# Performance work log

Measured on AMD Instinct MI355X. Metric: run time of the kernel, lower is better.

Reference implementation:

```python
"""One inference step of a one-layer hybrid decoder: Hymba-style parallel head groups
in which multi-head latent attention (DeepSeek-V3 MLA) and a Mamba-2 SSD mixer read the same
pre-normalised input through one combined input projection, each branch multiplied by a SiLU gate
of its own width, outputs concatenated into one output projection, sandwich RMSNorm around the
sub-layer.

Inputs:
  x_prompt    (BATCH, SEQ, D_MODEL)             new sequences, positions 0..SEQ-1
  x_sample    (DEC_BATCH, DEC_SEQ, D_MODEL)     new tokens at positions PAST_LEN..PAST_LEN+DEC_SEQ-1
  cache_ckv   (DEPTH, N_PHYS, PAGE_SIZE, KV_RANK)  paged normalised MLA KV latent
  cache_krope (DEPTH, N_PHYS, PAGE_SIZE, QK_ROPE)  paged rotated decoupled rotary key
  state_conv  (DEPTH, DEC_BATCH, CONV_W-1, CONV_DIM)  last raw x/B/C rows before the causal conv
  state_ssm   (DEPTH, DEC_BATCH, SSD_HEADS, SSD_HEADDIM, D_STATE)  SSD recurrent state
  page_table  (DEC_BATCH, N_PAGES) int32, N_PAGES = PAST_LEN // PAGE_SIZE
  weights, each with a leading DEPTH axis
Returns the tuple
  (y_prompt     (BATCH, SEQ, D_MODEL),
   y_sample     (DEC_BATCH, DEC_SEQ, D_MODEL),
   ckv_prompt   (DEPTH, BATCH, SEQ, KV_RANK),        new latent rows of the prompt tokens
   krope_prompt (DEPTH, BATCH, SEQ, QK_ROPE),
   conv_prompt  (DEPTH, BATCH, CONV_W-1, CONV_DIM),
   ssm_prompt   (DEPTH, BATCH, SSD_HEADS, SSD_HEADDIM, D_STATE),
   ckv_sample   (DEPTH, DEC_BATCH, DEC_SEQ, KV_RANK),  rows to append at positions PAST_LEN..
   krope_sample (DEPTH, DEC_BATCH, DEC_SEQ, QK_ROPE),
   conv_sample  (DEPTH, DEC_BATCH, CONV_W-1, CONV_DIM),
   ssm_sample   (DEPTH, DEC_BATCH, SSD_HEADS, SSD_HEADDIM, D_STATE))
"""
import math
import jax, jax.numpy as jnp
from jax import lax

D_MODEL = 1024
BATCH = 8
SEQ = 2048
DEPTH = 1
DEC_BATCH = 128
DEC_SEQ = 1
PAST_LEN = 8192
PAGE_SIZE = 128

D_MIX = 2 * D_MODEL
D_ATTN = D_MIX // 2
D_SSM = D_MIX - D_ATTN
MLA_HEADS = 8
QK_NOPE = 128
QK_ROPE = 64
V_HEAD = D_ATTN // MLA_HEADS
Q_RANK = 384
KV_RANK = 256
ROPE_THETA = 10000.0
SOFTMAX_SCALE = (QK_NOPE + QK_ROPE) ** -0.5
SSD_HEADDIM = 64
SSD_HEADS = D_SSM // SSD_HEADDIM
SSD_GROUPS = 2
HEADS_PER_GROUP = SSD_HEADS // SSD_GROUPS
D_STATE = 128
CONV_W = 4
CONV_DIM = D_SSM + 2 * SSD_GROUPS * D_STATE
CHUNK = 128
Q_BLOCK = 128
EPS = 1e-6
NEG_BIG = -1e30
SPLIT_POINTS = (Q_RANK,
                Q_RANK + KV_RANK,
                Q_RANK + KV_RANK + QK_ROPE,
                Q_RANK + KV_RANK + QK_ROPE + D_ATTN,
                Q_RANK + KV_RANK + QK_ROPE + D_ATTN + D_SSM,
                Q_RANK + KV_RANK + QK_ROPE + D_ATTN + D_SSM + CONV_DIM)
D_IN_PROJ = SPLIT_POINTS[-1] + SSD_HEADS


def _rmsnorm(x, w):
    xf = x.astype(jnp.float32)
    y = xf * lax.rsqrt(jnp.mean(xf * xf, axis=-1, keepdims=True) + EPS)
    return (y * w.astype(jnp.float32)).astype(x.dtype)


def _rope(x, pos):
    half = QK_ROPE // 2
    inv_freq = ROPE_THETA ** (-jnp.arange(half, dtype=jnp.float32) / half)
    ang = pos.astype(jnp.float32)[:, None] * inv_freq[None, :]
    cos = jnp.cos(ang)[None, :, None, :]
    sin = jnp.sin(ang)[None, :, None, :]
    xf = x.astype(jnp.float32)
    x1, x2 = xf[..., :half], xf[..., half:]
    return jnp.concatenate([x1 * cos - x2 * sin, x1 * sin + x2 * cos], axis=-1).astype(x.dtype)


def _in_projection(x, lw):
    h = _rmsnorm(x, lw['norm_pre'])
    return jnp.split(h @ lw['w_in'], SPLIT_POINTS, axis=-1)


def _mla_qk(q_a, c_raw, kr_raw, pos, lw):
    b, s, _ = q_a.shape
    q = (_rmsnorm(q_a, lw['q_a_norm']) @ lw['w_q_b']).reshape(b, s, MLA_HEADS, QK_NOPE + QK_ROPE)
    q_rope = _rope(q[..., QK_NOPE:], pos)
    q_lat = jnp.einsum('bshn,rhn->bshr', q[..., :QK_NOPE], lw['w_uk'])
    ckv = _rmsnorm(c_raw, lw['kv_a_norm'])
    k_rope = _rope(kr_raw[:, :, None, :], pos)[:, :, 0, :]
    return q_lat, q_rope, ckv, k_rope


def _latent_attention(q_lat, q_rope, ckv, k_rope, q_pos, k_pos):
    sc = (jnp.einsum('bqhr,bkr->bhqk', q_lat, ckv)
          + jnp.einsum('bqhe,bke->bhqk', q_rope, k_rope)).astype(jnp.float32) * SOFTMAX_SCALE
    sc = jnp.where(k_pos[None, None, None, :] <= q_pos[None, None, :, None], sc, NEG_BIG)
    p = jax.nn.softmax(sc, axis=-1).astype(ckv.dtype)
    return jnp.einsum('bhqk,bkr->bqhr', p, ckv)


def _mla_out(o_lat, z_attn, lw):
    b, s = o_lat.shape[:2]
    o = jnp.einsum('bshr,rhv->bshv', o_lat, lw['w_uv']).reshape(b, s, D_ATTN)
    return o * jax.nn.silu(z_attn)


def _causal_conv(xbc, prev, lw):
    s = xbc.shape[1]
    xp = jnp.concatenate([prev.astype(xbc.dtype), xbc], axis=1)
    w = lw['conv_w']
    acc = lw['conv_b'] + xp[:, 0:s, :] * w[0]
    for k in range(1, CONV_W):
        acc = acc + xp[:, k:k + s, :] * w[k]
    return jax.nn.silu(acc), xp[:, -(CONV_W - 1):, :]


def _ssd_pre(xbc_act, dt_raw, lw):
    b, s, _ = xbc_act.shape
    f = xbc_act.astype(jnp.float32)
    xs = f[..., :D_SSM].reshape(b, s, SSD_GROUPS, HEADS_PER_GROUP, SSD_HEADDIM)
    bm = f[..., D_SSM:D_SSM + SSD_GROUPS * D_STATE].reshape(b, s, SSD_GROUPS, D_STATE)
    cm = f[..., D_SSM + SSD_GROUPS * D_STATE:].reshape(b, s, SSD_GROUPS, D_STATE)
    dt = jax.nn.softplus(dt_raw.astype(jnp.float32) + lw['dt_bias'].astype(jnp.float32))
    dt = dt.reshape(b, s, SSD_GROUPS, HEADS_PER_GROUP)
    a = -jnp.exp(lw['a_log'].astype(jnp.float32)).reshape(SSD_GROUPS, HEADS_PER_GROUP)
    return xs, bm, cm, dt, dt * a


def _segsum(x):
    t = x.shape[-1]
    xr = jnp.broadcast_to(x[..., :, None], x.shape + (t,))
    idx = jnp.arange(t)
    cs = jnp.cumsum(jnp.where(idx[:, None] > idx[None, :], xr, 0.0), axis=-2)
    return jnp.where(idx[:, None] >= idx[None, :], cs, -jnp.inf)


def _ssd_chunked(xs, dt, da, bm, cm):
    b, s = xs.shape[:2]
    nc = s // CHUNK
    xdt = (xs * dt[..., None]).reshape(b, nc, CHUNK, SSD_GROUPS, HEADS_PER_GROUP, SSD_HEADDIM)
    a = da.reshape(b, nc, CHUNK, SSD_GROUPS, HEADS_PER_GROUP).transpose(0, 3, 4, 1, 2)
    bc = bm.reshape(b, nc, CHUNK, SSD_GROUPS, D_STATE)
    cc = cm.reshape(b, nc, CHUNK, SSD_GROUPS, D_STATE)
    a_cum = jnp.cumsum(a, axis=-1)
    decay_in = jnp.exp(_segsum(a))
    cb = jnp.einsum('bclgn,bcsgn->bcgls', cc, bc)
    y_diag = jnp.einsum('bcgls,bgjcls,bcsgjp->bclgjp', cb, decay_in, xdt)
    decay_to_end = jnp.exp(a_cum[..., -1:] - a_cum)
    chunk_states = jnp.einsum('bclgn,bgjcl,bclgjp->bcgjpn', bc, decay_to_end, xdt)
    chunk_states = jnp.concatenate([jnp.zeros_like(chunk_states[:, :1]), chunk_states], axis=1)
    decay_chunk = jnp.exp(_segsum(jnp.pad(a_cum[..., -1], ((0, 0), (0, 0), (0, 0), (1, 0)))))
    states = jnp.einsum('bgjzc,bcgjpn->bzgjpn', decay_chunk, chunk_states)
    y_off = jnp.einsum('bclgn,bcgjpn,bgjcl->bclgjp', cc, states[:, :-1], jnp.exp(a_cum))
    y = (y_diag + y_off).reshape(b, s, SSD_GROUPS, HEADS_PER_GROUP, SSD_HEADDIM)
    return y, states[:, -1]


def _ssd_recurrent(xs, dt, da, bm, cm, h0):
    def step(h, inp):
        x_t, dt_t, da_t, b_t, c_t = inp
        h = jnp.exp(da_t)[..., None, None] * h + jnp.einsum('bgjp,bgn->bgjpn', x_t * dt_t[..., None], b_t)
        return h, jnp.einsum('bgjpn,bgn->bgjp', h, c_t)
    seq_major = tuple(jnp.swapaxes(v, 0, 1) for v in (xs, dt, da, bm, cm))
    h, ys = lax.scan(step, h0, seq_major)
    return jnp.swapaxes(ys, 0, 1), h


def _ssd_out(y, xs, z_ssm, lw):
    b, s = y.shape[:2]
    d = lw['d_skip'].astype(jnp.float32).reshape(SSD_GROUPS, HEADS_PER_GROUP)[..., None]
    y = (y + d * xs).reshape(b, s, D_SSM)
    gated = (y * jax.nn.silu(z_ssm.astype(jnp.float32))).reshape(b, s, SSD_GROUPS, D_SSM // SSD_GROUPS)
    out = _rmsnorm(gated, lw['ssm_norm'].reshape(SSD_GROUPS, D_SSM // SSD_GROUPS))
    return out.reshape(b, s, D_SSM).astype(z_ssm.dtype)


def _merge(x, o_attn, y_ssm, lw):
    mix = jnp.concatenate([o_attn, y_ssm], axis=-1)
    return x + _rmsnorm(mix @ lw['w_out'], lw['norm_post'])


def _prompt_layer(x, lw):
    b, s, _ = x.shape
    pos = jnp.arange(s, dtype=jnp.int32)
    q_a, c_raw, kr_raw, z_attn, z_ssm, xbc, dt_raw = _in_projection(x, lw)
    q_lat, q_rope, ckv, k_rope = _mla_qk(q_a, c_raw, kr_raw, pos, lw)
    nb = s // Q_BLOCK
    blocks = (q_lat.reshape(b, nb, Q_BLOCK, MLA_HEADS, KV_RANK).swapaxes(0, 1),
              q_rope.reshape(b, nb, Q_BLOCK, MLA_HEADS, QK_ROPE).swapaxes(0, 1),
              pos.reshape(nb, Q_BLOCK))
    o_lat = lax.map(lambda blk: _latent_attention(blk[0], blk[1], ckv, k_rope, blk[2], pos), blocks)
    o_lat = o_lat.swapaxes(0, 1).reshape(b, s, MLA_HEADS, KV_RANK)
    o_attn = _mla_out(o_lat, z_attn, lw)
    conv_prev = jnp.zeros((b, CONV_W - 1, CONV_DIM), xbc.dtype)
    xbc_act, conv_state = _causal_conv(xbc, conv_prev, lw)
    xs, bm, cm, dt, da = _ssd_pre(xbc_act, dt_raw, lw)
    y, h_final = _ssd_chunked(xs, dt, da, bm, cm)
    y_ssm = _ssd_out(y, xs, z_ssm, lw)
    out = _merge(x, o_attn, y_ssm, lw)
    return out, ckv, k_rope, conv_state, h_final.reshape(b, SSD_HEADS, SSD_HEADDIM, D_STATE)


def _sample_layer(x, cache_ckv, cache_krope, conv_prev, h0, page_table, lw):
    b, s, _ = x.shape
    past = page_table.shape[1] * PAGE_SIZE
    pos = past + jnp.arange(s, dtype=jnp.int32)
    q_a, c_raw, kr_raw, z_attn, z_ssm, xbc, dt_raw = _in_projection(x, lw)
    q_lat, q_rope, ckv, k_rope = _mla_qk(q_a, c_raw, kr_raw, pos, lw)
    ckv_past = cache_ckv[page_table].reshape(b, past, KV_RANK)
    kr_past = cache_krope[page_table].reshape(b, past, QK_ROPE)
    keys_c = jnp.concatenate([ckv_past.astype(ckv.dtype), ckv], axis=1)
    keys_r = jnp.concatenate([kr_past.astype(k_rope.dtype), k_rope], axis=1)
    k_pos = jnp.arange(past + s, dtype=jnp.int32)
    o_lat = _latent_attention(q_lat, q_rope, keys_c, keys_r, pos, k_pos)
    o_attn = _mla_out(o_lat, z_attn, lw)
    xbc_act, conv_state = _causal_conv(xbc, conv_prev, lw)
    xs, bm, cm, dt, da = _ssd_pre(xbc_act, dt_raw, lw)
    h_init = h0.astype(jnp.float32).reshape(b, SSD_GROUPS, HEADS_PER_GROUP, SSD_HEADDIM, D_STATE)
    y, h = _ssd_recurrent(xs, dt, da, bm, cm, h_init)
    y_ssm = _ssd_out(y, xs, z_ssm, lw)
    out = _merge(x, o_attn, y_ssm, lw)
    return out, ckv, k_rope, conv_state, h.reshape(b, SSD_HEADS, SSD_HEADDIM, D_STATE)


def setup_inputs(seed: int = 0) -> dict:
    key = jax.random.key(seed)
    ks = jax.random.split(key, 24)
    f32 = jnp.float32
    n_pages = PAST_LEN // PAGE_SIZE
    n_used = DEC_BATCH * n_pages
    n_phys = n_used + n_used // 4

    def nrm(k, shape, scale):
        return jax.random.normal(k, shape, f32) * scale

    def gain(k, n):
        return 1.0 + 0.05 * jax.random.normal(k, (DEPTH, n), f32)

    page_table = jax.random.permutation(ks[0], n_phys)[:n_used].reshape(DEC_BATCH, n_pages).astype(jnp.int32)
    dt0 = jnp.exp(jax.random.uniform(ks[1], (DEPTH, SSD_HEADS), f32, math.log(1e-3), math.log(1e-1)))
    dt_bias = dt0 + jnp.log(-jnp.expm1(-dt0))
    a_log = jnp.log(jax.random.uniform(ks[2], (DEPTH, SSD_HEADS), f32, 1.0, 16.0))
    return {
        'x_prompt': nrm(ks[3], (BATCH, SEQ, D_MODEL), 1.0),
        'x_sample': nrm(ks[4], (DEC_BATCH, DEC_SEQ, D_MODEL), 1.0),
        'cache_ckv': nrm(ks[5], (DEPTH, n_phys, PAGE_SIZE, KV_RANK), 1.0),
        'cache_krope': nrm(ks[6], (DEPTH, n_phys, PAGE_SIZE, QK_ROPE), 1.0),
        'state_conv': nrm(ks[7], (DEPTH, DEC_BATCH, CONV_W - 1, CONV_DIM), 1.0),
        'state_ssm': nrm(ks[8], (DEPTH, DEC_BATCH, SSD_HEADS, SSD_HEADDIM, D_STATE), 0.1),
        'page_table': page_table,
        'norm_pre': gain(ks[9], D_MODEL),
        'w_in': nrm(ks[10], (DEPTH, D_MODEL, D_IN_PROJ), D_MODEL ** -0.5),
        'q_a_norm': gain(ks[11], Q_RANK),
        'w_q_b': nrm(ks[12], (DEPTH, Q_RANK, MLA_HEADS * (QK_NOPE + QK_ROPE)), Q_RANK ** -0.5),
        'kv_a_norm': gain(ks[13], KV_RANK),
        'w_uk': nrm(ks[14], (DEPTH, KV_RANK, MLA_HEADS, QK_NOPE), KV_RANK ** -0.5),
        'w_uv': nrm(ks[15], (DEPTH, KV_RANK, MLA_HEADS, V_HEAD), KV_RANK ** -0.5),
        'conv_w': nrm(ks[16], (DEPTH, CONV_W, CONV_DIM), CONV_W ** -0.5),
        'conv_b': nrm(ks[17], (DEPTH, CONV_DIM), 0.02),
        'dt_bias': dt_bias,
        'a_log': a_log,
        'd_skip': 1.0 + 0.1 * jax.random.normal(ks[18], (DEPTH, SSD_HEADS), f32),
        'ssm_norm': gain(ks[19], D_SSM),
        'w_out': nrm(ks[20], (DEPTH, D_MIX, D_MODEL), D_MIX ** -0.5),
        'norm_post': gain(ks[21], D_MODEL),
    }


def reference(x_prompt, x_sample, cache_ckv, cache_krope, state_conv, state_ssm, page_table,
              norm_pre, w_in, q_a_norm, w_q_b, kv_a_norm, w_uk, w_uv, conv_w, conv_b,
              dt_bias, a_log, d_skip, ssm_norm, w_out, norm_post):
    y_prompt, y_sample = x_prompt, x_sample
    ckv_p, kr_p, conv_p, ssm_p = [], [], [], []
    ckv_s, kr_s, conv_s, ssm_s = [], [], [], []
    for l in range(DEPTH):
        lw = {'norm_pre': norm_pre[l], 'w_in': w_in[l], 'q_a_norm': q_a_norm[l], 'w_q_b': w_q_b[l],
              'kv_a_norm': kv_a_norm[l], 'w_uk': w_uk[l], 'w_uv': w_uv[l], 'conv_w': conv_w[l],
              'conv_b': conv_b[l], 'dt_bias': dt_bias[l], 'a_log': a_log[l], 'd_skip': d_skip[l],
              'ssm_norm': ssm_norm[l], 'w_out': w_out[l], 'norm_post': norm_post[l]}
        y_prompt, c1, k1, v1, h1 = _prompt_layer(y_prompt, lw)
        y_sample, c2, k2, v2, h2 = _sample_layer(y_sample, cache_ckv[l], cache_krope[l], state_conv[l],
                                                 state_ssm[l], page_table, lw)
        ckv_p.append(c1); kr_p.append(k1); conv_p.append(v1); ssm_p.append(h1)
        ckv_s.append(c2); kr_s.append(k2); conv_s.append(v2); ssm_s.append(h2)
    ckv_prompt, krope_prompt = jnp.stack(ckv_p), jnp.stack(kr_p)
    conv_prompt, ssm_prompt = jnp.stack(conv_p), jnp.stack(ssm_p)
    ckv_sample, krope_sample = jnp.stack(ckv_s), jnp.stack(kr_s)
    conv_sample, ssm_sample = jnp.stack(conv_s), jnp.stack(ssm_s)
    return (y_prompt, y_sample, ckv_prompt, krope_prompt, conv_prompt, ssm_prompt,
            ckv_sample, krope_sample, conv_sample, ssm_sample)
```

## Files before the change

### kernel.hip

```cpp
#include <hip/hip_runtime.h>
#include <cstdint>
#include <cstdio>
#define GAS __attribute__((address_space(1)))
#define LAS __attribute__((address_space(3)))
#define XB_TMO      128
#define XB_XCNT(j)  (256  + 64 * (j))
#define XB_XSUB(j)  (1280 + 64 * (j))
#define XB_XGEN(j)  (2304 + 64 * (j))
#define XB_TOP      3328
#define XB_TOPGEN   3392
#define XCD_BAR_WORDS 3456
#define XB_SPIN_CAP (1u << 24)

__device__ __forceinline__ unsigned xb_ld(unsigned* p)              { return __hip_atomic_load(p, __ATOMIC_RELAXED, __HIP_MEMORY_SCOPE_AGENT); }
__device__ __forceinline__ unsigned xb_add(unsigned* p, unsigned v) { return __hip_atomic_fetch_add(p, v, __ATOMIC_RELAXED, __HIP_MEMORY_SCOPE_AGENT); }
__device__ __forceinline__ unsigned xb_lane() { unsigned l_; asm volatile("v_mbcnt_lo_u32_b32 %0, -1, 0\n\tv_mbcnt_hi_u32_b32 %0, -1, %0" : "=v"(l_)); return l_; }
__device__ __forceinline__ unsigned xb_xcc_id() { return (unsigned)__builtin_amdgcn_s_getreg((3 << 11) | 20) & 0xFu; }
#define XB_SPIN(cond, bar) do { unsigned _sp = 0; while (cond) { __builtin_amdgcn_s_sleep(1); \
    if ((++_sp & 255u) == 0u) { if (xb_ld(&(bar)[XB_TMO])) break; if (_sp > XB_SPIN_CAP) { atomicAdd(&(bar)[XB_TMO], 1u); break; } } } } while (0)

struct XcdBarrier {
    unsigned* bar; unsigned x; unsigned w0;
    volatile LAS unsigned* st;
};

__device__ __forceinline__ XcdBarrier xcd_barrier_post(unsigned* bar, volatile LAS unsigned* st) {
    XcdBarrier b; b.bar = bar; b.x = xb_xcc_id(); b.st = st; b.w0 = (unsigned)(__builtin_amdgcn_readfirstlane(threadIdx.x >> 6) == 0);
    if (threadIdx.x == 0) (void)xb_add(&bar[XB_XCNT(b.x)], 1u);
    return b;
}
__device__ __forceinline__ void xcd_barrier_complete(unsigned* bar, unsigned x, unsigned& nloc, unsigned& nx) {
    const unsigned G = gridDim.x * gridDim.y * gridDim.z;
    unsigned sum, cnt, mine, sp = 0u;
    for (;;) {
        sum = 0u; cnt = 0u; mine = 0u;
#pragma unroll
        for (unsigned j = 0; j < 16; ++j) { const unsigned c = xb_ld(&bar[XB_XCNT(j)]); sum += c; cnt += (c > 0u) ? 1u : 0u; mine = (j == x) ? c : mine; }
        if (sum == G) break;
        __builtin_amdgcn_s_sleep(1);
        if ((++sp & 255u) == 0u) { if (xb_ld(&bar[XB_TMO])) break; if (sp > XB_SPIN_CAP) { atomicAdd(&bar[XB_TMO], 1u); break; } }
    }
    nloc = mine > 0u ? mine : 1u; nx = cnt > 0u ? cnt : 1u;
}

__device__ __forceinline__ void xcd_barrier(const XcdBarrier& b) {
    asm volatile("s_waitcnt vmcnt(0)" ::: "memory");
    __syncthreads();
    if (b.w0 && xb_lane() == 0u) {
        unsigned* bar = b.bar;
        __builtin_amdgcn_s_waitcnt(0);
        unsigned nloc = b.st[0], nx = b.st[1];
        if (nloc == 0u) { xcd_barrier_complete(bar, b.x, nloc, nx); b.st[0] = nloc; b.st[1] = nx; }
        const unsigned old = xb_add(&bar[XB_XSUB(b.x)], 1u);
        const unsigned gen = old / nloc;
        if (old + 1u == (gen + 1u) * nloc) {
            __builtin_amdgcn_fence(__ATOMIC_RELEASE, "agent");
            asm volatile("s_waitcnt vmcnt(0)" ::: "memory");
            const unsigned og = xb_add(&bar[XB_TOP], 1u);
            const unsigned tg = og / nx;
            if (og + 1u == (tg + 1u) * nx) xb_add(&bar[XB_TOPGEN], 1u);
            else XB_SPIN(xb_ld(&bar[XB_TOPGEN]) == tg, bar);
            __builtin_amdgcn_fence(__ATOMIC_ACQUIRE, "agent");
            xb_add(&bar[XB_XGEN(b.x)], 1u);
            asm volatile("s_waitcnt vmcnt(0)" ::: "memory");
        } else {
            XB_SPIN(xb_ld(&bar[XB_XGEN(b.x)]) == gen, bar);
            __builtin_amdgcn_fence(__ATOMIC_ACQUIRE, "agent");
            asm volatile("s_waitcnt vmcnt(0)" ::: "memory");
        }
    }
    __syncthreads();
}
namespace nv {
constexpr int D_MODEL = 1024, BATCH = 8, SEQ = 2048, DEC = 128, PAST = 8192, PAGE = 128, NPAGES = 64;
constexpr int NTOK = BATCH * SEQ, MT = NTOK + DEC;
constexpr int HEADS = 8, NOPE = 128, ROPE = 64, QRANK = 384, KVR = 256, VH = 128, DATTN = 1024, DSSM = 1024, DMIX = 2048;
constexpr int SH = 16, HD = 64, NG = 2, DSTATE = 128, CONVD = 1536, NPROJ = 4304;
constexpr int C_QA = 0, C_CR = 384, C_KR = 640, C_ZA = 704, C_ZS = 1728, C_XBC = 2752, C_DT = 4288;
constexpr float EPS = 1e-6f;
constexpr int QK = KVR + ROPE;

template <bool TRANSB>
__device__ __forceinline__ void gemm_vb(int vb, int t, float* sh, const float* __restrict__ A, const float* __restrict__ B, float* __restrict__ C, int M, int N, int K,
                                        int lda, int ldb, int ldc, long sA, long sB, long sC, int gx, int gy) {
    float (*As)[65] = (float (*)[65])sh; float (*Bs)[65] = (float (*)[65])(sh + 16 * 65);
    const int bx = vb % gx, by = (vb / gx) % gy, bz = vb / (gx * gy);
    A += sA * bz; B += sB * bz; C += sC * bz;
    const int tx = t & 15, ty = t >> 4, m0 = by * 64, n0 = bx * 64;
    float acc[4][4] = {};
    for (int k0 = 0; k0 < K; k0 += 16) {
        for (int i = t; i < 1024; i += 256) { const int mm = i >> 4, kk = i & 15; const int m = m0 + mm; As[kk][mm] = (m < M) ? A[(long)m * lda + k0 + kk] : 0.f; }
        if (TRANSB) { for (int i = t; i < 1024; i += 256) { const int nn = i >> 4, kk = i & 15; const int n = n0 + nn; Bs[kk][nn] = (n < N) ? B[(long)n * ldb + k0 + kk] : 0.f; } }
        else        { for (int i = t; i < 1024; i += 256) { const int kk = i >> 6, nn = i & 63; const int n = n0 + nn; Bs[kk][nn] = (n < N) ? B[(long)(k0 + kk) * ldb + n] : 0.f; } }
        __syncthreads();
#pragma unroll
        for (int kk = 0; kk < 16; ++kk) {
            float a[4], b[4];
#pragma unroll
            for (int i = 0; i < 4; ++i) { a[i] = As[kk][ty * 4 + i]; b[i] = Bs[kk][tx * 4 + i]; }
#pragma unroll
            for (int i = 0; i < 4; ++i)
#pragma unroll
                for (int j = 0; j < 4; ++j) acc[i][j] += a[i] * b[j];
        }
        __syncthreads();
    }
#pragma unroll
    for (int i = 0; i < 4; ++i) { const int m = m0 + ty * 4 + i; if (m >= M) continue;
#pragma unroll
        for (int j = 0; j < 4; ++j) { const int n = n0 + tx * 4 + j; if (n < N) C[(long)m * ldc + n] = acc[i][j]; } }
}
__device__ __forceinline__ float block_sum256(float v, float* sh, int t) {
    for (int o = 32; o > 0; o >>= 1) v += __shfl_xor(v, o);
    __syncthreads();
    if ((t & 63) == 0) sh[t >> 6] = v;
    __syncthreads();
    return sh[0] + sh[1] + sh[2] + sh[3];
}
__device__ __forceinline__ float block_max256(float v, float* sh, int t) {
    for (int o = 32; o > 0; o >>= 1) v = fmaxf(v, __shfl_xor(v, o));
    __syncthreads();
    if ((t & 63) == 0) sh[t >> 6] = v;
    __syncthreads();
    return fmaxf(fmaxf(sh[0], sh[1]), fmaxf(sh[2], sh[3]));
}
__device__ __forceinline__ void rmsnorm_vb(int vb, int t, float* sh, const float* in, long ld_in, const float* w, float* out, long ld_out, float* out2, long ld_out2, int ncols) {
    const float* r = in + (long)vb * ld_in;
    float s = 0.f; for (int c = t; c < ncols; c += 256) { const float v = r[c]; s += v * v; }
    s = block_sum256(s, sh, t);
    const float rstd = 1.0f / sqrtf(s / (float)ncols + EPS);
    for (int c = t; c < ncols; c += 256) { const float v = r[c] * rstd * w[c]; out[(long)vb * ld_out + c] = v; if (out2) out2[(long)vb * ld_out2 + c] = v; }
}
__device__ __forceinline__ float siluf(float v) { return v / (1.0f + expf(-v)); }
__device__ __forceinline__ int tok_pos(int row) { return row < NTOK ? (row % SEQ) : PAST; }
__device__ __forceinline__ void rope_cs(int pos, int j, float& c, float& s) {
    const double inv = exp(-(double)j / 32.0 * log(10000.0)); const double a = (double)pos * inv; c = (float)cos(a); s = (float)sin(a);
}
__device__ __forceinline__ void rope_q_vb(int vb, int t, const float* q192, float* qcat) {
    const int row = vb, h = t >> 5, j = t & 31;
    float c, s; rope_cs(tok_pos(row), j, c, s);
    const float x1 = q192[(long)row * 1536 + h * 192 + 128 + j], x2 = q192[(long)row * 1536 + h * 192 + 160 + j];
    qcat[((long)row * 8 + h) * QK + 256 + j] = x1 * c - x2 * s; qcat[((long)row * 8 + h) * QK + 288 + j] = x1 * s + x2 * c;
}
__device__ __forceinline__ void rope_k_vb(int vb, int t, const float* proj, float* kcat, float* out_p, float* out_s) {
    const int row = vb * 8 + (t >> 5), j = t & 31; if (row >= MT) return;
    float c, s; rope_cs(tok_pos(row), j, c, s);
    const float x1 = proj[(long)row * NPROJ + C_KR + j], x2 = proj[(long)row * NPROJ + C_KR + 32 + j];
    const float a = x1 * c - x2 * s, b = x1 * s + x2 * c;
    kcat[(long)row * QK + 256 + j] = a; kcat[(long)row * QK + 288 + j] = b;
    float* o = row < NTOK ? out_p + (long)row * 64 : out_s + (long)(row - NTOK) * 64; o[j] = a; o[32 + j] = b;
}
__device__ __forceinline__ void qlat_vb(int vb, int t, float* sh, const float* q192, const float* w_uk, float* qcat) {
    float (*qs)[128] = (float (*)[128])sh;
    const int row = vb;
    for (int i = t; i < 1024; i += 256) qs[i >> 7][i & 127] = q192[(long)row * 1536 + (i >> 7) * 192 + (i & 127)];
    __syncthreads();
    const int r = t;
    for (int h = 0; h < 8; ++h) { const float* w = w_uk + ((long)r * 8 + h) * 128; float a = 0.f; for (int n = 0; n < 128; ++n) a += qs[h][n] * w[n]; qcat[((long)row * 8 + h) * QK + r] = a; }
}
__device__ __forceinline__ void softmax_vb(int vb, int t, float* sh, float* S, float scale) {
    const long rowi = vb; const int s = (int)((rowi % (SEQ * 8)) >> 3); float* r = S + rowi * SEQ;
    float m = -3.0e38f; for (int k = t; k <= s; k += 256) m = fmaxf(m, r[k] * scale);
    m = block_max256(m, sh, t);
    float l = 0.f; for (int k = t; k < SEQ; k += 256) { float e = 0.f; if (k <= s) { e = expf(r[k] * scale - m); l += e; } r[k] = e; }
    l = block_sum256(l, sh, t); const float inv = 1.0f / l;
    for (int k = t; k <= s; k += 256) r[k] *= inv;
}
__device__ __forceinline__ void dec_attn_vb(int vb, int t, float* sh, const float* qcat, const float* kcat, const float* cache_ckv, const float* cache_kr, const int* page_table, float* olat, float scale, float* scratch) {
    float* q = sh + 8;
    const int b = vb >> 3, h = vb & 7, row = NTOK + b;
    float* sc = scratch + (long)vb * 8256;
    __syncthreads();
    for (int i = t; i < QK; i += 256) q[i] = qcat[((long)row * 8 + h) * QK + i];
    __syncthreads();
    const int wv = t >> 6, lane = t & 63;
    for (int k = wv; k <= PAST; k += 4) {
        float a = 0.f;
        if (k < PAST) { const long pg = page_table[b * NPAGES + (k >> 7)]; const float* c = cache_ckv + (pg * PAGE + (k & 127)) * KVR; const float* kr = cache_kr + (pg * PAGE + (k & 127)) * ROPE;
            for (int i = lane; i < KVR; i += 64) a += q[i] * c[i]; a += q[256 + lane] * kr[lane]; }
        else { const float* c = kcat + (long)row * QK; for (int i = lane; i < QK; i += 64) a += q[i] * c[i]; }
        for (int o = 32; o > 0; o >>= 1) a += __shfl_xor(a, o);
        if (lane == 0) sc[k] = a * scale;
    }
    __threadfence_block(); __syncthreads();
    float m = -3.0e38f; for (int k = t; k <= PAST; k += 256) m = fmaxf(m, sc[k]);
    m = block_max256(m, sh, t);
    float l = 0.f; for (int k = t; k <= PAST; k += 256) { const float e = expf(sc[k] - m); sc[k] = e; l += e; }
    l = block_sum256(l, sh, t); __threadfence_block(); __syncthreads();
    const int r = t; float o = 0.f;
    for (int k = 0; k < PAST; ++k) { const long pg = page_table[b * NPAGES + (k >> 7)]; o += sc[k] * cache_ckv[(pg * PAGE + (k & 127)) * KVR + r]; }
    o += sc[PAST] * kcat[(long)row * QK + r];
    olat[((long)row * 8 + h) * KVR + r] = o / l;
}
__device__ __forceinline__ void uv_gate_vb(int vb, int t, float* sh, const float* olat, const float* w_uv, const float* proj, float* mix) {
    const int row = vb >> 2, h = (vb & 3) * 2 + (t >> 7), v = t & 127; float* os = sh + (t >> 7) * 256;
    __syncthreads();
    os[v] = olat[((long)row * 8 + h) * KVR + v]; os[v + 128] = olat[((long)row * 8 + h) * KVR + 128 + v];
    __syncthreads();
    float a = 0.f; for (int r = 0; r < 256; ++r) a += os[r] * w_uv[((long)r * 8 + h) * 128 + v];
    mix[(long)row * DMIX + h * 128 + v] = a * siluf(proj[(long)row * NPROJ + C_ZA + h * 128 + v]);
}
__device__ __forceinline__ void conv_vb(int vb, int t, const float* proj, const float* state_conv, const float* conv_w, const float* conv_b, float* xact, float* out_cp, float* out_cs) {
    const int row = vb;
    for (int c = t; c < CONVD; c += 256) {
        float xp[4];
        if (row < NTOK) { const int s = row % SEQ; for (int k = 0; k < 4; ++k) { const int ss = s + k - 3; xp[k] = ss >= 0 ? proj[(long)(row + k - 3) * NPROJ + C_XBC + c] : 0.f; }
            if (s >= SEQ - 3) out_cp[((long)(row / SEQ) * 3 + (s - (SEQ - 3))) * CONVD + c] = xp[3]; }
        else { const int b = row - NTOK; for (int k = 0; k < 3; ++k) xp[k] = state_conv[((long)b * 3 + k) * CONVD + c]; xp[3] = proj[(long)row * NPROJ + C_XBC + c];
            for (int k = 0; k < 3; ++k) out_cs[((long)b * 3 + k) * CONVD + c] = xp[k + 1]; }
        float a = conv_b[c]; for (int k = 0; k < 4; ++k) a += xp[k] * conv_w[k * CONVD + c];
        xact[(long)row * CONVD + c] = siluf(a);
    }
}
__device__ __forceinline__ void ssd_rec_vb(int vb, int t, const float* xact, const float* proj, const float* dt_bias, const float* a_log, const float* h0, float* y, float* hout, int row0_stride, int row_base, int steps) {
    const int seq = vb >> 4, hd = vb & 15, g = hd >> 3, p = t >> 2, nb = (t & 3) * 32;
    float h[32];
    for (int i = 0; i < 32; ++i) h[i] = h0 ? h0[(((long)seq * 16 + hd) * 64 + p) * 128 + nb + i] : 0.f;
    const float A = -expf(a_log[hd]), dtb = dt_bias[hd];
    for (int tt = 0; tt < steps; ++tt) {
        const long row = row_base + (long)seq * row0_stride + tt;
        const float* xr = xact + row * CONVD;
        float dtr = proj[row * NPROJ + C_DT + hd] + dtb; const float dt = dtr > 20.f ? dtr : log1pf(expf(dtr));
        const float dec = expf(dt * A), xd = xr[hd * 64 + p] * dt;
        const float* Bv = xr + 1024 + g * 128 + nb; const float* Cv = xr + 1280 + g * 128 + nb;
        float acc = 0.f;
#pragma unroll
        for (int i = 0; i < 32; ++i) { h[i] = dec * h[i] + xd * Bv[i]; acc += h[i] * Cv[i]; }
        acc += __shfl_xor(acc, 1); acc += __shfl_xor(acc, 2);
        if ((t & 3) == 0) y[row * DSSM + hd * 64 + p] = acc;
    }
    for (int i = 0; i < 32; ++i) hout[(((long)seq * 16 + hd) * 64 + p) * 128 + nb + i] = h[i];
}
__device__ __forceinline__ void ssd_out_vb(int vb, int t, float* sh, const float* y, const float* xact, const float* proj, const float* d_skip, const float* ssm_norm, float* mix) {
    const int row = vb >> 1, g = vb & 1;
    float v[2]; float s = 0.f;
    for (int i = 0; i < 2; ++i) { const int c = g * 512 + t + i * 256; const int hd = c >> 6;
        const float yy = y[(long)row * DSSM + c] + d_skip[hd] * xact[(long)row * CONVD + c];
        v[i] = yy * siluf(proj[(long)row * NPROJ + C_ZS + c]); s += v[i] * v[i]; }
    s = block_sum256(s, sh, t); const float rstd = 1.0f / sqrtf(s / 512.f + EPS);
    for (int i = 0; i < 2; ++i) { const int c = g * 512 + t + i * 256; mix[(long)row * DMIX + 1024 + c] = v[i] * rstd * (ssm_norm ? ssm_norm[c] : 1.f); }
}
__device__ __forceinline__ void final_vb(int vb, int t, float* sh, const float* outp, const float* xp, const float* xs, const float* norm_post, float* yp, float* ys) {
    const int row = vb; const float* r = outp + (long)row * D_MODEL;
    const float* x = row < NTOK ? xp + (long)row * D_MODEL : xs + (long)(row - NTOK) * D_MODEL; float* o = row < NTOK ? yp + (long)row * D_MODEL : ys + (long)(row - NTOK) * D_MODEL;
    float s = 0.f; for (int c = t; c < D_MODEL; c += 256) s += r[c] * r[c];
    s = block_sum256(s, sh, t); const float rstd = 1.0f / sqrtf(s / 1024.f + EPS);
    for (int c = t; c < D_MODEL; c += 256) o[c] = x[c] + r[c] * rstd * norm_post[c];
}
struct Bufs { float *H, *PROJ, *QN, *Q192, *QCAT, *KCAT, *S, *OLAT, *XACT, *Y, *MIX, *OUTP, *DSC; };
__host__ __device__ inline void carve(unsigned char* base, size_t& off, size_t bytes, float** p) { *p = (float*)(base + off); off += (bytes + 255) & ~(size_t)255; }
__host__ __device__ inline void make_bufs(unsigned char* ws, Bufs& B) {
    size_t off = (size_t)1 << 30;
    carve(ws, off, (size_t)MT * 1024 * 4, &B.H); carve(ws, off, (size_t)MT * NPROJ * 4, &B.PROJ); carve(ws, off, (size_t)MT * 384 * 4, &B.QN); carve(ws, off, (size_t)MT * 1536 * 4, &B.Q192);
    carve(ws, off, (size_t)MT * 8 * QK * 4, &B.QCAT); carve(ws, off, (size_t)MT * QK * 4, &B.KCAT); carve(ws, off, (size_t)BATCH * SEQ * 8 * SEQ * 4, &B.S); carve(ws, off, (size_t)MT * 8 * KVR * 4, &B.OLAT);
    carve(ws, off, (size_t)MT * CONVD * 4, &B.XACT); carve(ws, off, (size_t)MT * DSSM * 4, &B.Y); carve(ws, off, (size_t)MT * DMIX * 4, &B.MIX); carve(ws, off, (size_t)MT * 1024 * 4, &B.OUTP);
    carve(ws, off, (size_t)DEC * 8 * 8256 * 4, &B.DSC);
}
}
namespace mk {
using namespace nv;
typedef unsigned short bf16;
typedef unsigned v4u __attribute__((ext_vector_type(4)));
typedef unsigned v2u __attribute__((ext_vector_type(2)));
typedef float f32x4 __attribute__((ext_vector_type(4)));
typedef float f32x2 __attribute__((ext_vector_type(2)));
typedef short bf16x8 __attribute__((ext_vector_type(8)));
constexpr int MP = 16640;
constexpr int N1P = 4352;
#define LDS_WAIT() asm volatile("s_waitcnt lgkmcnt(0)" ::: "memory")
#define VM_WAIT() asm volatile("s_waitcnt vmcnt(0)" ::: "memory")
__device__ __forceinline__ unsigned f2bf(float f) { unsigned u = __builtin_bit_cast(unsigned, f); return (u + 0x7fffu + ((u >> 16) & 1u)) >> 16; }
__device__ __forceinline__ unsigned pk2(float lo, float hi) { return f2bf(lo) | (f2bf(hi) << 16); }
__device__ __forceinline__ float bf2f(unsigned short b) { return __builtin_bit_cast(float, (unsigned)b << 16); }
__device__ __forceinline__ float wave_sum(float v) {
#pragma unroll
    for (int o = 1; o < 64; o <<= 1) v += __shfl_xor(v, o);
    return v;
}
constexpr size_t MiB = 1u << 20;
constexpr size_t WS_WIN = 2 * MiB;
constexpr size_t WS_XN = 16 * MiB;
__device__ __forceinline__ void p0_transpose_item(const float* W, int K, int N, const float* kscale, int ksoff, bf16* WT, int row_off, LAS float* scr, int item, int nblk, int lane) {
    const int kb = item / nblk, nb = item % nblk, k0 = 64 * kb, n0 = 32 * nb;
#pragma unroll 8
    for (int i = 0; i < 32; ++i) { const int kk = 2 * i + (lane >> 5); const int n = n0 + (lane & 31);
        float v = (n < N) ? W[(size_t)(k0 + kk) * N + n] : 0.f; if (kscale && k0 + kk >= ksoff) v *= kscale[k0 + kk - ksoff]; scr[kk * 33 + (lane & 31)] = v; }
    LDS_WAIT(); asm volatile("" ::: "memory");
    const int c = lane & 7;
#pragma unroll
    for (int j = 0; j < 4; ++j) { const int n = (lane >> 3) + 8 * j; const LAS float* s = scr + (8 * c) * 33 + n;
        v4u o; o.x = pk2(s[0 * 33], s[1 * 33]); o.y = pk2(s[2 * 33], s[3 * 33]); o.z = pk2(s[4 * 33], s[5 * 33]); o.w = pk2(s[6 * 33], s[7 * 33]);
        *(GAS v4u*)(WT + (size_t)(row_off + n0 + n) * K + k0 + 8 * c) = o; }
    LDS_WAIT(); asm volatile("" ::: "memory");
}
__device__ __forceinline__ void xn_row(const float* xrow, bf16* orow, int lane) {
    GAS unsigned long long* o8 = (GAS unsigned long long*)orow + lane;
    if (!xrow) {
#pragma unroll
        for (int j = 0; j < 4; ++j) o8[64 * j] = 0ull;
        return; }
    const GAS f32x4* xr = (const GAS f32x4*)xrow + lane;
    f32x4 v[4]; float s = 0.f;
#pragma unroll
    for (int j = 0; j < 4; ++j) { v[j] = xr[64 * j]; s += (v[j].x * v[j].x + v[j].y * v[j].y) + (v[j].z * v[j].z + v[j].w * v[j].w); }
    const float rstd = 1.f / sqrtf(wave_sum(s) * (1.f / 1024.f) + EPS);
#pragma unroll
    for (int j = 0; j < 4; ++j) o8[64 * j] = (unsigned long long)pk2(v[j].x * rstd, v[j].y * rstd) | ((unsigned long long)pk2(v[j].z * rstd, v[j].w * rstd) << 32);
}
}
namespace mk {
constexpr size_t WS_WQ = 12 * MiB;
constexpr size_t WS_TAB = 14 * MiB + 512 * 1024;
constexpr size_t WS_QA = 50 * MiB;
constexpr size_t WS_KB = 64 * MiB;
constexpr size_t WS_DTV = 76 * MiB;
constexpr size_t WS_QB = 80 * MiB;
constexpr size_t WS_XACT = 164 * MiB;
constexpr size_t WS_WOUT = 216 * MiB;
constexpr size_t WS_MIX = 224 * MiB;
constexpr size_t CTL_SSQ2 = 65536 + 131072;
constexpr size_t WS_KRR = 304 * MiB;
constexpr size_t WS_DTR = 296 * MiB;
constexpr size_t WS_XBR = 320 * MiB;
constexpr size_t WS_ZA = 372 * MiB;
constexpr size_t WS_ZS = 408 * MiB;
constexpr size_t CTL_SSQG = 65536 + 3 * 131072;
constexpr size_t CTL_SSQ = 65536;
constexpr float QSCALE = 0.07216878364870322f * 1.4426950408889634f;
__device__ __forceinline__ void tab_item(float* tab, int idx) { const int p = idx >> 5, j = idx & 31; float c, s; rope_cs(p < 2048 ? p : PAST, j, c, s); tab[p * 64 + j] = c; tab[p * 64 + 32 + j] = s; }
__device__ __forceinline__ void wq_item(const float* w_q_b, const float* w_uk, const float* q_a_norm, bf16* WQ, int item, int lane) {
    const int h = item / 320, cc = item % 320;
#pragma unroll 1
    for (int i = 0; i < 6; ++i) { const int k = lane + 64 * i; float a = 0.f;
        if (cc < 256) { const f32x4* wr = (const f32x4*)(w_q_b + (size_t)k * 1536 + h * 192); const f32x4* ur = (const f32x4*)(w_uk + ((size_t)cc * 8 + h) * 128);
#pragma unroll 8
            for (int n = 0; n < 32; ++n) { const f32x4 x = wr[n], y = ur[n]; a += (x.x * y.x + x.y * y.y) + (x.z * y.z + x.w * y.w); } }
        else { const int e = (cc - 256) & 1, j = (cc - 256) >> 1; a = w_q_b[(size_t)k * 1536 + h * 192 + 128 + 32 * e + j]; }
        WQ[(size_t)item * 384 + k] = (bf16)f2bf(a * q_a_norm[k]); }
}
__device__ __forceinline__ float softplusf(float v) { return v > 20.f ? v : log1pf(expf(v)); }
__device__ __forceinline__ float silu_fast(float v) { return v / (1.0f + __expf(-v)); }
__device__ __forceinline__ void p2_row(int row, int lane, const float* KRR, const float* DTR, const bf16* XBR, const float* kv_a_norm, const float* tab, const float* dt_bias, const float* conv_w, const float* conv_b, const float* state_conv,
                                       bf16* KB, float* DTV, bf16* XACT, float* ckv_p, float* ckv_s, float* kr_p, float* kr_s, float* conv_s) {
    const int pidx = row < NTOK ? (row % SEQ) : 2048;
    {
        float* dst = row < NTOK ? ckv_p + (size_t)row * 256 : ckv_s + (size_t)(row - NTOK) * 256;
        const f32x4 v = *(const f32x4*)(dst + 4 * lane); const float ss = wave_sum((v.x * v.x + v.y * v.y) + (v.z * v.z + v.w * v.w));
        const float rstd = 1.0f / sqrtf(ss * (1.f / 256.f) + EPS); const f32x4 w = *(const f32x4*)(kv_a_norm + 4 * lane); const f32x4 o = v * rstd * w;
        *(f32x4*)(dst + 4 * lane) = o;
        v2u pk; pk.x = pk2(o.x, o.y); pk.y = pk2(o.z, o.w); *(v2u*)(KB + (size_t)row * QK + 4 * lane) = pk; }
    if (lane < 32) {
        const float x1 = KRR[(size_t)row * 64 + lane], x2 = KRR[(size_t)row * 64 + 32 + lane], c = tab[pidx * 64 + lane], s = tab[pidx * 64 + 32 + lane];
        const float a = x1 * c - x2 * s, b = x1 * s + x2 * c; float* dst = row < NTOK ? kr_p + (size_t)row * 64 : kr_s + (size_t)(row - NTOK) * 64; dst[lane] = a; dst[32 + lane] = b;
        KB[(size_t)row * QK + 256 + lane] = (bf16)f2bf(a); KB[(size_t)row * QK + 288 + lane] = (bf16)f2bf(b); }
    if (lane < 16) DTV[(size_t)row * 16 + lane] = softplusf(DTR[(size_t)row * 16 + lane] + dt_bias[lane]);
#pragma unroll 1
    for (int i = 0; i < 3; ++i) {
        const int c0 = 8 * lane + 512 * i; float xp[4][8];
        if (row < NTOK) { const int s = row % SEQ;
#pragma unroll
            for (int k = 0; k < 4; ++k) { const bool ok = s + k - 3 >= 0; const v4u w = ok ? *(const v4u*)(XBR + (size_t)(row + k - 3) * CONVD + c0) : (v4u){0u, 0u, 0u, 0u};
                xp[k][0] = bf2f((unsigned short)(w.x & 0xffffu)); xp[k][1] = bf2f((unsigned short)(w.x >> 16)); xp[k][2] = bf2f((unsigned short)(w.y & 0xffffu)); xp[k][3] = bf2f((unsigned short)(w.y >> 16));
                xp[k][4] = bf2f((unsigned short)(w.z & 0xffffu)); xp[k][5] = bf2f((unsigned short)(w.z >> 16)); xp[k][6] = bf2f((unsigned short)(w.w & 0xffffu)); xp[k][7] = bf2f((unsigned short)(w.w >> 16)); } }
        else { const int b = row - NTOK;
#pragma unroll
            for (int k = 0; k < 3; ++k) { const float* src = state_conv + ((size_t)b * 3 + k) * CONVD + c0;
#pragma unroll
                for (int e = 0; e < 8; ++e) xp[k][e] = src[e]; }
            { const v4u w = *(const v4u*)(XBR + (size_t)row * CONVD + c0);
                xp[3][0] = bf2f((unsigned short)(w.x & 0xffffu)); xp[3][1] = bf2f((unsigned short)(w.x >> 16)); xp[3][2] = bf2f((unsigned short)(w.y & 0xffffu)); xp[3][3] = bf2f((unsigned short)(w.y >> 16));
                xp[3][4] = bf2f((unsigned short)(w.z & 0xffffu)); xp[3][5] = bf2f((unsigned short)(w.z >> 16)); xp[3][6] = bf2f((unsigned short)(w.w & 0xffffu)); xp[3][7] = bf2f((unsigned short)(w.w >> 16)); }
#pragma unroll
            for (int k = 0; k < 2; ++k) { float* d = conv_s + ((size_t)b * 3 + k) * CONVD + c0;
#pragma unroll
                for (int e = 0; e < 8; ++e) d[e] = xp[k + 1][e]; } }
        float o[8];
#pragma unroll
        for (int e = 0; e < 8; ++e) { float a = conv_b[c0 + e];
#pragma unroll
            for (int k = 0; k < 4; ++k) a += xp[k][e] * conv_w[k * CONVD + c0 + e];
            o[e] = siluf(a); }
        v4u pk; pk.x = pk2(o[0], o[1]); pk.y = pk2(o[2], o[3]); pk.z = pk2(o[4], o[5]); pk.w = pk2(o[6], o[7]);
        *(v4u*)(XACT + (size_t)row * CONVD + c0) = pk; }
}
}
namespace at {
using namespace mk;
typedef float f32x16 __attribute__((ext_vector_type(16)));
typedef short s16x4 __attribute__((ext_vector_type(4)));
constexpr int KVBUF = 40960, PX_OFF = 3 * KVBUF, PX_PAIR = 32 * 144, MX_OFF = PX_OFF + 4 * PX_PAIR, LB_OFF = MX_OFF + 1024, AT_LDS_END = LB_OFF + 1024;
constexpr size_t WS_WUVF = 292 * MiB;
__device__ __forceinline__ void wuvf_item(const float* w_uv, bf16* WUVF, int item, int lane) {
    const int vt = item & 3, s2 = (item >> 2) & 1, c = (item >> 3) & 3, kh = (item >> 5) & 1, head = item >> 6, vv = lane & 31, h2 = lane >> 5;
    unsigned w[4];
#pragma unroll
    for (int jj = 0; jj < 4; ++jj) { float e[2];
#pragma unroll
        for (int q = 0; q < 2; ++q) { const int j = 2 * jj + q, r = 128 * kh + 32 * c + 16 * s2 + 8 * (j >> 2) + 4 * h2 + (j & 3); e[q] = w_uv[((size_t)r * 8 + head) * 128 + 32 * vt + vv]; }
        w[jj] = pk2(e[0], e[1]); }
    *(v4u*)(WUVF + ((size_t)item * 64 + lane) * 8) = (v4u){w[0], w[1], w[2], w[3]};
}
__device__ __forceinline__ void glds16(const void* gsrc, unsigned lds_dst) { unsigned keep;
    asm volatile("s_mov_b32 %0, m0\n\ts_mov_b32 m0, %2\n\ts_nop 0\n\tglobal_load_lds_dwordx4 %1, off\n\ts_mov_b32 m0, %0" : "=&s"(keep) : "v"(gsrc), "s"(lds_dst) : "memory"); }
typedef float f32x2_t __attribute__((ext_vector_type(2))); typedef __bf16 bf16x2_t __attribute__((ext_vector_type(2)));
__device__ __forceinline__ unsigned cvtpk(float lo, float hi) { f32x2_t v = {lo, hi}; bf16x2_t b = __builtin_convertvector(v, bf16x2_t); return __builtin_bit_cast(unsigned, b); }
__device__ __forceinline__ s16x4 vtr(unsigned addr) { typedef short v4i16_t __attribute__((ext_vector_type(4))); return __builtin_bit_cast(s16x4, __builtin_amdgcn_ds_read_tr16_b64_v4i16((LAS v4i16_t*)(size_t)addr)); }
#define AT_BAR(N) asm volatile("s_waitcnt vmcnt(" #N ") lgkmcnt(0)\n\ts_barrier" ::: "memory")
#define AT_BARL() asm volatile("s_waitcnt lgkmcnt(0)\n\ts_barrier" ::: "memory")

__device__ __forceinline__ void attn_unit(LAS unsigned char* L, const bf16* __restrict__ QB, const bf16* __restrict__ KB, int b, int hg, int j, const bf16* __restrict__ WUVF, const bf16* __restrict__ ZA, bf16* __restrict__ MIX, int wave, int lane) {
    const int pair = wave >> 1, kh = wave & 1, h = hg * 4 + pair;
    const int q0 = 32 * j, NT = (j >> 1) + 1, rowbase = b * SEQ;
    const int ql = lane & 31, hh = lane >> 5;
    const unsigned lds0 = (unsigned)(size_t)L;
    bf16x8 qf[20];
    const bf16* kbase = KB + (size_t)rowbase * QK;
    unsigned soff0, soff4;
    { const int row4 = 4 * wave + (lane >> 4), ch = (lane & 15) ^ (((row4 & 3) << 2) | ((row4 >> 2) & 3));
      soff0 = (unsigned)(row4 * QK + 8 * ch);
      const int rb = wave >> 2, g = wave & 3, row8 = 8 * g + (lane >> 3), ch8 = (lane & 7) ^ ((row8 >> 1) & 7);
      soff4 = (unsigned)((32 * rb + row8) * QK + 256 + 8 * ch8); }
#define AT_DMA(t, bufi) do { const bf16* _s = kbase + (size_t)(t) * 64 * QK; const unsigned _d = lds0 + (bufi) * KVBUF + wave * 1024; \
        _Pragma("unroll") for (int _i = 0; _i < 4; ++_i) glds16(_s + soff0 + (32 * (_i >> 1) * QK + 128 * (_i & 1)), (unsigned)__builtin_amdgcn_readfirstlane(_d + _i * 8192)); \
        glds16(_s + soff4, (unsigned)__builtin_amdgcn_readfirstlane(_d + 32768)); } while (0)
    const unsigned wq = (unsigned)(hh ^ (((ql & 3) << 2) | ((ql >> 2) & 3)));
    const unsigned wr = (unsigned)(hh ^ ((ql >> 1) & 7));
    const unsigned ka = lds0 + (kh * 2) * 8192 + 256 * ql, kr = lds0 + 32768 + kh * 4096 + 128 * ql;
    unsigned vbase[2];
    { const int blk = (lane >> 4) & 1, qq = (lane & 15) >> 2, p = lane & 3, x = 2 * blk + (p >> 1);
#pragma unroll
      for (int t = 0; t < 2; ++t) { const int y = (2 * hh + t) & 3; vbase[t] = lds0 + (unsigned)(2048 * hh + 1024 * t + 256 * qq + 64 * qq + 16 * (x ^ y) + 8 * (p & 1)); } }
    const unsigned pxw = lds0 + PX_OFF + pair * PX_PAIR + ql * 144 + (32 * kh + 4 * hh) * 2;
    const unsigned pxr = lds0 + PX_OFF + pair * PX_PAIR + ql * 144 + 16 * hh;
    LAS float* MX = (LAS float*)(L + MX_OFF) + pair * 64; LAS float* LB = (LAS float*)(L + LB_OFF) + pair * 64;
    f32x16 oacc[4];
#pragma unroll
    for (int c = 0; c < 4; ++c) oacc[c] = (f32x16){};
    float m_ref = 0.f, lsum = 0.f;
    AT_DMA(0, 0); if (NT > 1) AT_DMA(1, 1);
    { const bf16* qp = QB + (size_t)(rowbase + q0 + ql) * 2560 + h * 320 + 8 * hh;
#pragma unroll
      for (int ks = 0; ks < 20; ++ks) qf[ks] = *(const bf16x8*)(qp + 16 * ks);
#pragma unroll
      for (int ks = 0; ks < 20; ++ks) asm volatile("" : "+v"(qf[ks])); }
    int buf = 0;
    for (int t = 0; t < NT; ++t) {
        if (t + 1 < NT) AT_BAR(5); else AT_BAR(0);
        if (t + 2 < NT) { const int nb = buf == 0 ? 2 : buf - 1; AT_DMA(t + 2, nb); }
        const unsigned kvb = (unsigned)buf * KVBUF;
        f32x16 sacc = (f32x16){};
#pragma unroll
        for (int g4 = 0; g4 < 5; ++g4) {
            bf16x8 kf[4];
#pragma unroll
            for (int i = 0; i < 4; ++i) { const int ks = 4 * g4 + i;
                if (ks < 16) kf[i] = *(const LAS bf16x8*)(size_t)(ka + kvb + (ks >> 3) * 8192 + 16 * ((unsigned)(2 * (ks & 7)) ^ wq));
                else kf[i] = *(const LAS bf16x8*)(size_t)(kr + kvb + 16 * ((unsigned)(2 * (ks - 16)) ^ wr)); }
#pragma unroll
            for (int i = 0; i < 4; ++i) sacc = __builtin_amdgcn_mfma_f32_32x32x16_bf16(kf[i], qf[4 * g4 + i], sacc, 0, 0, 0);
            asm volatile("" ::: "memory");
        }
        if (t == NT - 1) {
            const int qg = q0 + ql, kb0 = 64 * t + 32 * kh + 4 * hh;
#pragma unroll
            for (int r = 0; r < 16; ++r) { const int kg = kb0 + (r & 3) + 8 * (r >> 2); if (kg > qg) sacc[r] = -INFINITY; }
        }
        float mx = sacc[0];
#pragma unroll
        for (int r = 1; r < 16; ++r) mx = fmaxf(mx, sacc[r]);
        mx = fmaxf(mx, __shfl_xor(mx, 32));
#pragma unroll
        for (int r = 0; r < 16; ++r) { sacc[r] = __builtin_amdgcn_exp2f(sacc[r] - m_ref); lsum += sacc[r]; }
#pragma unroll
        for (int g = 0; g < 4; ++g) { v2u w; w.x = cvtpk(sacc[4 * g], sacc[4 * g + 1]); w.y = cvtpk(sacc[4 * g + 2], sacc[4 * g + 3]); *(LAS v2u*)(size_t)(pxw + 16 * g) = w; }
        if (hh == 0) MX[kh * 32 + ql] = mx;
        AT_BARL();
        const float mxp = MX[(kh ^ 1) * 32 + ql];
        bf16x8 pf[4];
#pragma unroll
        for (int i = 0; i < 4; ++i) pf[i] = *(const LAS bf16x8*)(size_t)(pxr + 64 * (i >> 1) + 32 * (i & 1));
#pragma unroll
        for (int i = 0; i < 4; ++i) {
            const unsigned vb = kvb + (unsigned)(((i >> 1) * 2 + kh) * 8192 + 4096 * (i & 1));
#pragma unroll
            for (int c = 0; c < 4; ++c) { const s16x4 lo = vtr((vbase[0] + vb) ^ (unsigned)(c << 6)), hi = vtr((vbase[1] + vb) ^ (unsigned)(c << 6));
                const bf16x8 vf = (bf16x8){lo[0], lo[1], lo[2], lo[3], hi[0], hi[1], hi[2], hi[3]};
                oacc[c] = __builtin_amdgcn_mfma_f32_32x32x16_bf16(vf, pf[i], oacc[c], 0, 0, 0); }
            asm volatile("" ::: "memory");
        }
        const float m_new = fmaxf(m_ref, fmaxf(mx, mxp));
        if (__any(m_new != m_ref)) { const float al = __builtin_amdgcn_exp2f(m_ref - m_new); lsum *= al;
#pragma unroll
            for (int c = 0; c < 4; ++c) oacc[c] *= al;
            m_ref = m_new; }
        buf = buf == 2 ? 0 : buf + 1;
    }
    lsum += __shfl_xor(lsum, 32);
    if (hh == 0) LB[kh * 32 + ql] = lsum;
    AT_BARL();
    { int l_; asm volatile("v_mbcnt_lo_u32_b32 %0, -1, 0\n\tv_mbcnt_hi_u32_b32 %0, -1, %0" : "=v"(l_)); lane = l_; }
    const int qe = lane & 31, he = lane >> 5;
    const float inv = 1.0f / (LB[qe] + LB[32 + qe]);
    f32x16 uacc[4];
#pragma unroll
    for (int vt = 0; vt < 4; ++vt) uacc[vt] = (f32x16){};
    { const bf16* wf = WUVF + ((size_t)((h * 2 + kh) * 32) * 64 + lane) * 8;
#pragma unroll
      for (int c = 0; c < 4; ++c)
#pragma unroll
        for (int s2 = 0; s2 < 2; ++s2) {
            v4u ow; ow.x = cvtpk(oacc[c][8 * s2], oacc[c][8 * s2 + 1]); ow.y = cvtpk(oacc[c][8 * s2 + 2], oacc[c][8 * s2 + 3]); ow.z = cvtpk(oacc[c][8 * s2 + 4], oacc[c][8 * s2 + 5]); ow.w = cvtpk(oacc[c][8 * s2 + 6], oacc[c][8 * s2 + 7]);
#pragma unroll
            for (int vt = 0; vt < 4; ++vt) { const bf16x8 af = *(const bf16x8*)(wf + (size_t)(((c * 2 + s2) * 4 + vt) * 64) * 8);
                uacc[vt] = __builtin_amdgcn_mfma_f32_32x32x16_bf16(af, __builtin_bit_cast(bf16x8, ow), uacc[vt], 0, 0, 0); } } }
    { LAS float* xs = (LAS float*)(L) + (pair * 2 + kh) * 2048 + lane; LAS float* xr = (LAS float*)(L) + (pair * 2 + (kh ^ 1)) * 2048 + lane;
      f32x16 keep0, keep1;
      if (kh == 0) { keep0 = uacc[0]; keep1 = uacc[1];
#pragma unroll
          for (int r = 0; r < 16; ++r) { xs[r * 64] = uacc[2][r]; xs[(16 + r) * 64] = uacc[3][r]; } }
      else { keep0 = uacc[2]; keep1 = uacc[3];
#pragma unroll
          for (int r = 0; r < 16; ++r) { xs[r * 64] = uacc[0][r]; xs[(16 + r) * 64] = uacc[1][r]; } }
      AT_BARL();
      const bf16* zr = ZA + (size_t)(rowbase + q0 + qe) * 1024 + h * 128 + 64 * kh + 4 * he;
      bf16* mr = MIX + (size_t)(rowbase + q0 + qe) * DMIX + h * 128 + 64 * kh + 4 * he;
#pragma unroll
      for (int ti = 0; ti < 2; ++ti)
#pragma unroll
        for (int g = 0; g < 4; ++g) { const v2u zw = *(const v2u*)(zr + 32 * ti + 8 * g); const float z[4] = {bf2f((unsigned short)(zw.x & 0xffffu)), bf2f((unsigned short)(zw.x >> 16)), bf2f((unsigned short)(zw.y & 0xffffu)), bf2f((unsigned short)(zw.y >> 16))}; float o[4];
#pragma unroll
            for (int e = 0; e < 4; ++e) { const int r = 4 * g + e; o[e] = ((ti == 0 ? keep0[r] : keep1[r]) + xr[(ti * 16 + r) * 64]) * inv * z[e]; }
            v2u w; w.x = cvtpk(o[0], o[1]); w.y = cvtpk(o[2], o[3]); *(v2u*)(mr + 32 * ti + 8 * g) = w; }
      AT_BARL(); }
#undef AT_DMA
}
__device__ __forceinline__ void attn_phase(LAS unsigned char* L, const bf16* QB, const bf16* KB, const bf16* WUVF, const bf16* ZA, bf16* MIX, int wave, int lane) {
    for (int pi = blockIdx.x; pi < 512; pi += gridDim.x) { const int bh = pi >> 5, jp = pi & 31;
        attn_unit(L, QB, KB, bh >> 1, bh & 1, 63 - jp, WUVF, ZA, MIX, wave, lane);
        attn_unit(L, QB, KB, bh >> 1, bh & 1, jp, WUVF, ZA, MIX, wave, lane); }
    asm volatile("s_waitcnt vmcnt(0) lgkmcnt(0)" ::: "memory");
}
}
namespace dc {
using namespace at;
constexpr int QS_OFF = 2 * KVBUF, QS_ROW = 656, DPX_OFF = QS_OFF + 32 * QS_ROW, DMX_OFF = DPX_OFF + PX_PAIR, DLB_OFF = DMX_OFF + 256, DFLAG_OFF = DLB_OFF + 256;
constexpr size_t WS_PART = 300 * MiB;
constexpr size_t CTL_DCNT = 65536 + 2 * 131072;
constexpr int PREC = 260;
typedef float f32x4n __attribute__((ext_vector_type(4)));
__device__ __forceinline__ f32x4 ldnt(const float* p) { return __builtin_nontemporal_load((const f32x4*)p); }

__device__ __forceinline__ void dec_unit(LAS unsigned char* L, const bf16* __restrict__ QB, const bf16* __restrict__ KB, const float* __restrict__ cache_ckv, const float* __restrict__ cache_kr,
                                         const int* __restrict__ page_table, int b, int split, float* PART, unsigned* DCNT, const float* __restrict__ w_uv, const bf16* __restrict__ ZA, bf16* __restrict__ MIX, int wave, int lane) {
    const int row = NTOK + b, ql = lane & 31, hh = lane >> 5;
    const unsigned lds0 = (unsigned)(size_t)L;
    { const int tid = wave * 64 + lane;
      for (int i = tid; i < 32 * 40; i += 512) { const int r = i / 40, c = i % 40; v4u v = (v4u){0u, 0u, 0u, 0u}; if (r < 8) v = *(const v4u*)(QB + (size_t)row * 2560 + r * 320 + 8 * c);
          *(LAS v4u*)(size_t)(lds0 + QS_OFF + r * QS_ROW + 16 * c) = v; } }
    const int* pt = page_table + b * NPAGES + split * 32;
    constexpr int NT = 64;
    f32x4 sa[10], sb[10];
#define DC_LOAD(dst, t) do { const size_t _pg = (size_t)__builtin_amdgcn_readfirstlane(pt[(t) >> 1]); const size_t _k0 = _pg * PAGE + 64 * ((t) & 1) + 8 * wave; \
        _Pragma("unroll") for (int _i = 0; _i < 8; ++_i) dst[_i] = ldnt(cache_ckv + (_k0 + _i) * KVR + 4 * lane); \
        _Pragma("unroll") for (int _i = 0; _i < 2; ++_i) dst[8 + _i] = ldnt(cache_kr + _k0 * ROPE + 256 * _i + 4 * lane); } while (0)
    const int rbw = wave >> 2;
    unsigned wck;
    { const int ch = lane >> 1; wck = (unsigned)((rbw * 2 + (ch >> 4)) * 8192 + 8 * (lane & 1)); }
#define DC_WRITE(src, bufb) do { \
        _Pragma("unroll") for (int _i = 0; _i < 8; ++_i) { const int _r = (8 * wave + _i) & 31; const unsigned _a = lds0 + (bufb) + wck + 256 * _r + 16 * ((unsigned)((lane >> 1) & 15) ^ (unsigned)(((_r & 3) << 2) | ((_r >> 2) & 3))); \
            v2u _w; _w.x = cvtpk(src[_i].x, src[_i].y); _w.y = cvtpk(src[_i].z, src[_i].w); *(LAS v2u*)(size_t)_a = _w; } \
        _Pragma("unroll") for (int _i = 0; _i < 2; ++_i) { const int _r = (8 * wave + 4 * _i + (lane >> 4)) & 31; const unsigned _a = lds0 + (bufb) + 32768 + rbw * 4096 + 128 * _r + 16 * ((unsigned)((lane & 15) >> 1) ^ (unsigned)((_r >> 1) & 7)) + 8 * (lane & 1); \
            v2u _w; _w.x = cvtpk(src[8 + _i].x, src[8 + _i].y); _w.y = cvtpk(src[8 + _i].z, src[8 + _i].w); *(LAS v2u*)(size_t)_a = _w; } } while (0)
    const int kh = wave & 1;
    const unsigned wq = (unsigned)(hh ^ (((ql & 3) << 2) | ((ql >> 2) & 3))), wr = (unsigned)(hh ^ ((ql >> 1) & 7));
    const unsigned ka = lds0 + (kh * 2) * 8192 + 256 * ql, kr = lds0 + 32768 + kh * 4096 + 128 * ql;
    unsigned vbase[2];
    { const int blk = (lane >> 4) & 1, qq = (lane & 15) >> 2, p = lane & 3, x = 2 * blk + (p >> 1);
#pragma unroll
      for (int t = 0; t < 2; ++t) { const int y = (2 * hh + t) & 3; vbase[t] = lds0 + (unsigned)(2048 * hh + 1024 * t + 256 * qq + 64 * qq + 16 * (x ^ y) + 8 * (p & 1)); } }
    const unsigned qsr = lds0 + QS_OFF + ql * QS_ROW + 16 * hh;
    const unsigned pxw = lds0 + DPX_OFF + ql * 144 + (32 * kh + 4 * hh) * 2, pxr = lds0 + DPX_OFF + ql * 144 + 16 * hh;
    LAS float* MX = (LAS float*)(L + DMX_OFF); LAS float* LB = (LAS float*)(L + DLB_OFF);
    f32x16 oacc = (f32x16){};
    float m_ref = 0.f, lsum = 0.f;
    DC_LOAD(sa, 0); DC_LOAD(sb, 1);
#define DC_TILE(src, t) do { const unsigned kvb = (unsigned)(((t) & 1) * KVBUF); \
        DC_WRITE(src, kvb); \
        if ((t) + 2 < NT) DC_LOAD(src, (t) + 2); \
        AT_BARL(); \
        float mx = 0.f; \
        if (wave < 2) { f32x16 sacc = (f32x16){}; \
            _Pragma("unroll") for (int g4 = 0; g4 < 5; ++g4) { bf16x8 kf[4], qv[4]; \
                _Pragma("unroll") for (int i = 0; i < 4; ++i) { const int ks = 4 * g4 + i; qv[i] = *(const LAS bf16x8*)(size_t)(qsr + 32 * ks); \
                    if (ks < 16) kf[i] = *(const LAS bf16x8*)(size_t)(ka + kvb + (ks >> 3) * 8192 + 16 * ((unsigned)(2 * (ks & 7)) ^ wq)); \
                    else kf[i] = *(const LAS bf16x8*)(size_t)(kr + kvb + 16 * ((unsigned)(2 * (ks - 16)) ^ wr)); } \
                _Pragma("unroll") for (int i = 0; i < 4; ++i) sacc = __builtin_amdgcn_mfma_f32_32x32x16_bf16(kf[i], qv[i], sacc, 0, 0, 0); \
                asm volatile("" ::: "memory"); } \
            mx = sacc[0]; \
            _Pragma("unroll") for (int r = 1; r < 16; ++r) mx = fmaxf(mx, sacc[r]); \
            mx = fmaxf(mx, __shfl_xor(mx, 32)); \
            _Pragma("unroll") for (int r = 0; r < 16; ++r) { sacc[r] = __builtin_amdgcn_exp2f(sacc[r] - m_ref); lsum += sacc[r]; } \
            _Pragma("unroll") for (int g = 0; g < 4; ++g) { v2u w; w.x = cvtpk(sacc[4 * g], sacc[4 * g + 1]); w.y = cvtpk(sacc[4 * g + 2], sacc[4 * g + 3]); *(LAS v2u*)(size_t)(pxw + 16 * g) = w; } \
            if (hh == 0) MX[kh * 32 + ql] = mx; } \
        AT_BARL(); \
        { const float m_new = fmaxf(m_ref, fmaxf(MX[ql], MX[32 + ql])); \
          bf16x8 pf[4]; \
          _Pragma("unroll") for (int i = 0; i < 4; ++i) pf[i] = *(const LAS bf16x8*)(size_t)(pxr + 64 * (i >> 1) + 32 * (i & 1)); \
          _Pragma("unroll") for (int i = 0; i < 4; ++i) { const unsigned vb = kvb + (unsigned)(((i >> 1) * 2 + (wave >> 2)) * 8192 + 4096 * (i & 1)); \
              const s16x4 lo = vtr((vbase[0] + vb) ^ (unsigned)((wave & 3) << 6)), hi = vtr((vbase[1] + vb) ^ (unsigned)((wave & 3) << 6)); \
              const bf16x8 vf = (bf16x8){lo[0], lo[1], lo[2], lo[3], hi[0], hi[1], hi[2], hi[3]}; \
              oacc = __builtin_amdgcn_mfma_f32_32x32x16_bf16(vf, pf[i], oacc, 0, 0, 0); } \
          if (__any(m_new != m_ref)) { const float al = __builtin_amdgcn_exp2f(m_ref - m_new); lsum *= al; oacc *= al; m_ref = m_new; } } \
    } while (0)
#pragma unroll 1
    for (int t = 0; t < NT; t += 2) { DC_TILE(sa, t); DC_TILE(sb, t + 1); }
    lsum += __shfl_xor(lsum, 32);
    if (wave < 2 && hh == 0) LB[kh * 32 + ql] = lsum;
    AT_BARL();
    float* pr = PART + ((size_t)(b * 2 + split) * 8) * PREC;
    if (ql < 8) { float* ph = pr + ql * PREC;
        if (wave == 0 && hh == 0) { ph[0] = m_ref; ph[1] = LB[ql] + LB[32 + ql]; }
#pragma unroll
        for (int g = 0; g < 4; ++g) *(f32x4*)(ph + 4 + 32 * wave + 8 * g + 4 * hh) = (f32x4){oacc[4 * g], oacc[4 * g + 1], oacc[4 * g + 2], oacc[4 * g + 3]}; }
    __threadfence();
    asm volatile("s_waitcnt vmcnt(0) lgkmcnt(0)\n\ts_barrier" ::: "memory");
    LAS unsigned* flag = (LAS unsigned*)(L + DFLAG_OFF);
    if (wave == 0 && lane == 0) { const unsigned old = __hip_atomic_fetch_add(DCNT + b, 1u, __ATOMIC_RELAXED, __HIP_MEMORY_SCOPE_AGENT); *flag = old; }
    AT_BARL();
    const unsigned old = *flag;
    if (old == 1u) {
        __builtin_amdgcn_fence(__ATOMIC_ACQUIRE, "agent");
        const int h = wave;
        const float* p0 = PART + ((size_t)(b * 2 + 0) * 8 + h) * PREC; const float* p1 = PART + ((size_t)(b * 2 + 1) * 8 + h) * PREC;
        const float m0 = __hip_atomic_load(p0, __ATOMIC_RELAXED, __HIP_MEMORY_SCOPE_AGENT), l0 = __hip_atomic_load(p0 + 1, __ATOMIC_RELAXED, __HIP_MEMORY_SCOPE_AGENT);
        const float m1 = __hip_atomic_load(p1, __ATOMIC_RELAXED, __HIP_MEMORY_SCOPE_AGENT), l1 = __hip_atomic_load(p1 + 1, __ATOMIC_RELAXED, __HIP_MEMORY_SCOPE_AGENT);
        const f32x4 o0 = *(const f32x4*)(p0 + 4 + 4 * lane), o1 = *(const f32x4*)(p1 + 4 + 4 * lane);
        const bf16* qrow = QB + (size_t)row * 2560 + h * 320; const bf16* krow = KB + (size_t)row * QK;
        float sn = 0.f;
#pragma unroll
        for (int i = 0; i < 5; ++i) sn += bf2f(qrow[lane + 64 * i]) * bf2f(krow[lane + 64 * i]);
        sn = wave_sum(sn);
        const float m = fmaxf(fmaxf(m0, m1), sn), w0 = __builtin_amdgcn_exp2f(m0 - m), w1 = __builtin_amdgcn_exp2f(m1 - m), wn = __builtin_amdgcn_exp2f(sn - m);
        const float inv = 1.0f / (w0 * l0 + w1 * l1 + wn);
        const v2u kc = *(const v2u*)(krow + 4 * lane);
        const f32x4 cn = (f32x4){bf2f((unsigned short)(kc.x & 0xffffu)), bf2f((unsigned short)(kc.x >> 16)), bf2f((unsigned short)(kc.y & 0xffffu)), bf2f((unsigned short)(kc.y >> 16))};
        *(LAS f32x4*)(size_t)(lds0 + 16 * (h * 64 + lane)) = (o0 * w0 + o1 * w1 + cn * wn) * inv;
        asm volatile("s_waitcnt lgkmcnt(0)" ::: "memory");
        float a0 = 0.f, a1 = 0.f;
#pragma unroll 8
        for (int r = 0; r < 256; ++r) { const float ol = *(const LAS float*)(size_t)(lds0 + 4 * (h * 256 + r)); const f32x2 wv = *(const f32x2*)(w_uv + ((size_t)r * 8 + h) * 128 + 2 * lane); a0 += ol * wv.x; a1 += ol * wv.y; }
        const unsigned zw = *(const unsigned*)(ZA + (size_t)row * 1024 + h * 128 + 2 * lane);
        *(unsigned*)(MIX + (size_t)row * DMIX + h * 128 + 2 * lane) = cvtpk(a0 * bf2f((unsigned short)(zw & 0xffffu)), a1 * bf2f((unsigned short)(zw >> 16)));
    }
    AT_BARL();
#undef DC_LOAD
#undef DC_WRITE
#undef DC_TILE
}
__device__ __forceinline__ void dec_phase(LAS unsigned char* L, const bf16* QB, const bf16* KB, const float* cache_ckv, const float* cache_kr, const int* page_table, unsigned char* ws, const float* w_uv, const bf16* ZA, bf16* MIX, int wave, int lane) {
    for (int u = blockIdx.x; u < 256; u += gridDim.x) dec_unit(L, QB, KB, cache_ckv, cache_kr, page_table, u >> 1, u & 1, (float*)(ws + WS_PART), (unsigned*)(ws + CTL_DCNT), w_uv, ZA, MIX, wave, lane);
}
}
namespace sd {
using namespace at;
constexpr int CI_OFF = 0, BI_OFF = 32768, XT_OFF = 65536, XROW = 272, XE_OFF = XT_OFF + 64 * XROW, SB_OFF = XE_OFF + 64 * XROW, AC_OFF = SB_OFF + 64 * XROW, DT_OFF = AC_OFF + 512, SD_END = DT_OFF + 512;
constexpr float LOG2E = 1.4426950408889634f;

__device__ __forceinline__ void ssd_unit(LAS unsigned char* L, const bf16* __restrict__ XACT, const float* __restrict__ DTV, const float* __restrict__ a_log, const float* __restrict__ d_skip, const bf16* __restrict__ ZS, int b, int hd,
                                         bf16* __restrict__ MIX, float* __restrict__ SSQG, float* __restrict__ HOUT, int wave, int lane) {
    const int g = hd >> 3, ql = lane & 31, hh = lane >> 5, tid = wave * 64 + lane;
    const unsigned lds0 = (unsigned)(size_t)L;
    const int pt = wave >> 2, lt = pt == 0 ? (wave & 3) : 3 - (wave & 3), nt = wave & 3;
    const float A2 = -expf(a_log[hd]) * LOG2E;
    unsigned soffC, soffB;
    { const int row4 = 4 * wave + (lane >> 4), ch = (lane & 15) ^ (((row4 & 3) << 2) | ((row4 >> 2) & 3));
      soffC = (unsigned)(row4 * CONVD + 1280 + g * 128 + 8 * ch); soffB = (unsigned)(row4 * CONVD + 1024 + g * 128 + 8 * ch); }
    const unsigned wq = (unsigned)(hh ^ (((ql & 3) << 2) | ((ql >> 2) & 3)));
    unsigned vbase[2];
    { const int blk = (lane >> 4) & 1, qq = (lane & 15) >> 2, p = lane & 3, x = 2 * blk + (p >> 1);
#pragma unroll
      for (int t = 0; t < 2; ++t) { const int y = (2 * hh + t) & 3; vbase[t] = lds0 + BI_OFF + (unsigned)(2048 * hh + 1024 * t + 256 * qq + 64 * qq + 16 * (x ^ y) + 8 * (p & 1)); } }
    LAS float* AC = (LAS float*)(L + AC_OFF); LAS float* DT = (LAS float*)(L + DT_OFF);
    for (int i = tid; i < 64 * XROW / 16; i += 512) *(LAS v4u*)(size_t)(lds0 + SB_OFF + 16 * i) = (v4u){0u, 0u, 0u, 0u};
    f32x16 sacc = (f32x16){};
#pragma unroll 1
    for (int c = 0; c < 16; ++c) {
        const int r0 = b * SEQ + 128 * c;
        { const bf16* src = XACT + (size_t)r0 * CONVD;
#pragma unroll
          for (int lb = 0; lb < 4; ++lb) { glds16(src + (size_t)(32 * lb) * CONVD + soffC, (unsigned)__builtin_amdgcn_readfirstlane(lds0 + CI_OFF + lb * 8192 + wave * 1024));
                                           glds16(src + (size_t)(32 * lb) * CONVD + soffB, (unsigned)__builtin_amdgcn_readfirstlane(lds0 + BI_OFF + lb * 8192 + wave * 1024)); } }
        if (wave == 0) {
            const float d0 = DTV[(size_t)(r0 + lane) * 16 + hd], d1 = DTV[(size_t)(r0 + 64 + lane) * 16 + hd];
            float v0 = d0 * A2, v1 = d1 * A2;
#pragma unroll
            for (int o = 1; o < 64; o <<= 1) { const float u0 = __shfl_up(v0, o), u1 = __shfl_up(v1, o); if (lane >= o) { v0 += u0; v1 += u1; } }
            v1 += __shfl(v0, 63);
            AC[lane] = v0; AC[64 + lane] = v1; DT[lane] = d0; DT[64 + lane] = d1;
        }
        AT_BARL();
        { const int s = tid & 127, pg = tid >> 7; const float dts = DT[s], de = dts * __builtin_amdgcn_exp2f(AC[127] - AC[s]);
          const bf16* xs = XACT + (size_t)(r0 + s) * CONVD + hd * 64 + 16 * pg; const v4u xa = *(const v4u*)xs, xb = *(const v4u*)(xs + 8);
          const unsigned xw[8] = {xa.x, xa.y, xa.z, xa.w, xb.x, xb.y, xb.z, xb.w};
#pragma unroll
          for (int e = 0; e < 16; ++e) { const float xv = bf2f((unsigned short)((e & 1) ? (xw[e >> 1] >> 16) : (xw[e >> 1] & 0xffffu)));
              const unsigned a = (unsigned)((16 * pg + e) * XROW + 2 * s);
              *(LAS unsigned short*)(size_t)(lds0 + XT_OFF + a) = (unsigned short)f2bf(xv * dts); *(LAS unsigned short*)(size_t)(lds0 + XE_OFF + a) = (unsigned short)f2bf(xv * de); } }
        asm volatile("s_waitcnt vmcnt(0) lgkmcnt(0)\n\ts_barrier" ::: "memory");
        bf16x8 cf[8];
#pragma unroll
        for (int kk = 0; kk < 8; ++kk) cf[kk] = *(const LAS bf16x8*)(size_t)(lds0 + CI_OFF + lt * 8192 + 256 * ql + 16 * ((unsigned)(2 * kk) ^ wq));
        f32x16 yacc = (f32x16){};
#pragma unroll
        for (int kk = 0; kk < 8; ++kk) { const bf16x8 af = *(const LAS bf16x8*)(size_t)(lds0 + SB_OFF + (32 * pt + ql) * XROW + 2 * (16 * kk + 8 * hh));
            yacc = __builtin_amdgcn_mfma_f32_32x32x16_bf16(af, cf[kk], yacc, 0, 0, 0); }
        const float acl = AC[32 * lt + ql];
        yacc *= __builtin_amdgcn_exp2f(acl);
        for (int sb = 0; sb <= lt; ++sb) {
            f32x16 gacc = (f32x16){};
#pragma unroll
            for (int kk = 0; kk < 8; ++kk) { const bf16x8 bfr = *(const LAS bf16x8*)(size_t)(lds0 + BI_OFF + sb * 8192 + 256 * ql + 16 * ((unsigned)(2 * kk) ^ wq));
                gacc = __builtin_amdgcn_mfma_f32_32x32x16_bf16(bfr, cf[kk], gacc, 0, 0, 0); }
            const int lidx = 32 * lt + ql;
#pragma unroll
            for (int g4 = 0; g4 < 4; ++g4) { const int s0 = 32 * sb + 8 * g4 + 4 * hh; const f32x4 as = *(const LAS f32x4*)(size_t)(lds0 + AC_OFF + 4 * s0);
#pragma unroll
                for (int e = 0; e < 4; ++e) { const float f = __builtin_amdgcn_exp2f(acl - as[e]); gacc[4 * g4 + e] = (s0 + e <= lidx) ? gacc[4 * g4 + e] * f : 0.f; } }
#pragma unroll
            for (int s2 = 0; s2 < 2; ++s2) {
                v4u gw; gw.x = cvtpk(gacc[8 * s2], gacc[8 * s2 + 1]); gw.y = cvtpk(gacc[8 * s2 + 2], gacc[8 * s2 + 3]); gw.z = cvtpk(gacc[8 * s2 + 4], gacc[8 * s2 + 5]); gw.w = cvtpk(gacc[8 * s2 + 6], gacc[8 * s2 + 7]);
                const unsigned xa = lds0 + XT_OFF + (unsigned)((32 * pt + ql) * XROW + 2 * (32 * sb + 16 * s2 + 4 * hh));
                const v2u x0 = *(const LAS v2u*)(size_t)xa, x1 = *(const LAS v2u*)(size_t)(xa + 16);
                const v4u xf = (v4u){x0.x, x0.y, x1.x, x1.y};
                yacc = __builtin_amdgcn_mfma_f32_32x32x16_bf16(__builtin_bit_cast(bf16x8, xf), __builtin_bit_cast(bf16x8, gw), yacc, 0, 0, 0); }
        }
        { int le; asm volatile("v_mbcnt_lo_u32_b32 %0, -1, 0\n\tv_mbcnt_hi_u32_b32 %0, -1, %0" : "=v"(le));
          const int qe = le & 31, he = le >> 5; const size_t rowg = (size_t)(r0 + 32 * lt + qe); const int c0 = hd * 64 + 32 * pt + 4 * he;
          const bf16* xp = XACT + rowg * CONVD + c0; const bf16* zp = ZS + rowg * 1024 + c0; bf16* mp = MIX + rowg * DMIX + 1024 + c0;
          const float dsk = d_skip[hd]; float ss = 0.f;
#pragma unroll
          for (int g4 = 0; g4 < 4; ++g4) { const v2u xw = *(const v2u*)(xp + 8 * g4); const v2u zw = *(const v2u*)(zp + 8 * g4); const float z[4] = {bf2f((unsigned short)(zw.x & 0xffffu)), bf2f((unsigned short)(zw.x >> 16)), bf2f((unsigned short)(zw.y & 0xffffu)), bf2f((unsigned short)(zw.y >> 16))};
              const float xv[4] = {bf2f((unsigned short)(xw.x & 0xffffu)), bf2f((unsigned short)(xw.x >> 16)), bf2f((unsigned short)(xw.y & 0xffffu)), bf2f((unsigned short)(xw.y >> 16))}; float o[4];
#pragma unroll
              for (int e = 0; e < 4; ++e) { o[e] = (yacc[4 * g4 + e] + dsk * xv[e]) * z[e]; ss += o[e] * o[e]; }
              v2u w; w.x = cvtpk(o[0], o[1]); w.y = cvtpk(o[2], o[3]); *(v2u*)(mp + 8 * g4) = w; }
          ss += __shfl_xor(ss, 32);
          if (he == 0) atomicAdd(SSQG + rowg * 2 + g, ss); }
        sacc *= __builtin_amdgcn_exp2f(AC[127]);
#pragma unroll
        for (int kk = 0; kk < 8; ++kk) { const bf16x8 af = *(const LAS bf16x8*)(size_t)(lds0 + XE_OFF + (32 * pt + ql) * XROW + 2 * (16 * kk + 8 * hh));
            const unsigned vb = (unsigned)((kk >> 1) * 8192 + 4096 * (kk & 1));
            const s16x4 lo = vtr((vbase[0] + vb) ^ (unsigned)(nt << 6)), hi = vtr((vbase[1] + vb) ^ (unsigned)(nt << 6));
            const bf16x8 bfr = (bf16x8){lo[0], lo[1], lo[2], lo[3], hi[0], hi[1], hi[2], hi[3]};
            sacc = __builtin_amdgcn_mfma_f32_32x32x16_bf16(af, bfr, sacc, 0, 0, 0); }
        AT_BARL();
        if (c < 15) {
#pragma unroll
            for (int r = 0; r < 16; ++r) { const int p = 32 * pt + (r & 3) + 8 * (r >> 2) + 4 * hh;
                *(LAS unsigned short*)(size_t)(lds0 + SB_OFF + p * XROW + 2 * (32 * nt + ql)) = (unsigned short)f2bf(sacc[r]); }
        }
    }
    { float* hp = HOUT + ((size_t)(b * 16 + hd) * 64) * 128 + 32 * nt + ql;
#pragma unroll
      for (int r = 0; r < 16; ++r) hp[(size_t)(32 * pt + (r & 3) + 8 * (r >> 2) + 4 * hh) * 128] = sacc[r]; }
    AT_BARL();
}
__device__ __forceinline__ void ssd_phase(LAS unsigned char* L, const bf16* XACT, const float* DTV, const float* a_log, const float* d_skip, const bf16* ZS, bf16* MIX, float* SSQG, float* HOUT, int wave, int lane) {
    for (int u = blockIdx.x; u < 128; u += gridDim.x) ssd_unit(L, XACT, DTV, a_log, d_skip, ZS, u >> 4, u & 15, MIX, SSQG, HOUT, wave, lane);
    asm volatile("s_waitcnt vmcnt(0) lgkmcnt(0)" ::: "memory");
}
__device__ __forceinline__ void ssd_dec_unit(LAS unsigned char* L, const bf16* __restrict__ XACT, const float* __restrict__ DTV, const float* __restrict__ a_log, const float* __restrict__ d_skip, const bf16* __restrict__ ZS,
                                             const float* __restrict__ h0, int b, int g, bf16* __restrict__ MIX, float* __restrict__ HOUT, int wave, int lane) {
    const int hd = g * 8 + wave, row = NTOK + b, n4 = lane & 31, pr = lane >> 5;
    const bf16* xr = XACT + (size_t)row * CONVD;
    const float dt = DTV[(size_t)row * 16 + hd], dec = expf(-expf(a_log[hd]) * dt);
    const v2u bw = *(const v2u*)(xr + 1024 + g * 128 + 4 * n4), cw = *(const v2u*)(xr + 1280 + g * 128 + 4 * n4);
    const f32x4 Bv = (f32x4){bf2f((unsigned short)(bw.x & 0xffffu)), bf2f((unsigned short)(bw.x >> 16)), bf2f((unsigned short)(bw.y & 0xffffu)), bf2f((unsigned short)(bw.y >> 16))};
    const f32x4 Cv = (f32x4){bf2f((unsigned short)(cw.x & 0xffffu)), bf2f((unsigned short)(cw.x >> 16)), bf2f((unsigned short)(cw.y & 0xffffu)), bf2f((unsigned short)(cw.y >> 16))};
    const float* hin = h0 + ((size_t)(b * 16 + hd) * 64) * 128 + 4 * n4; float* hout = HOUT + ((size_t)(b * 16 + hd) * 64) * 128 + 4 * n4;
    LAS float* GY = (LAS float*)L + wave * 64;
    const float dsk = d_skip[hd];
#pragma unroll 4
    for (int i = 0; i < 32; ++i) { const int p = 2 * i + pr; const float xv = bf2f(xr[hd * 64 + p]);
        f32x4 h = __builtin_nontemporal_load((const f32x4*)(hin + (size_t)p * 128)); h = h * dec + Bv * (xv * dt);
        __builtin_nontemporal_store(h, (f32x4*)(hout + (size_t)p * 128));
        float y = (h.x * Cv.x + h.y * Cv.y) + (h.z * Cv.z + h.w * Cv.w);
#pragma unroll
        for (int o = 1; o < 32; o <<= 1) y += __shfl_xor(y, o);
        if (n4 == 0) GY[p] = (y + dsk * xv) * bf2f(ZS[(size_t)row * 1024 + hd * 64 + p]); }
    AT_BARL();
    { LAS float* G = (LAS float*)L; const int tid = wave * 64 + lane; const float v = G[tid]; float ss = wave_sum(v * v);
      LAS float* RS = (LAS float*)L + 512; if (lane == 0) RS[wave] = ss;
      AT_BARL();
      float tot = 0.f;
#pragma unroll
      for (int w = 0; w < 8; ++w) tot += RS[w];
      const float rstd = 1.0f / sqrtf(tot * (1.f / 512.f) + EPS);
      MIX[(size_t)row * DMIX + 1024 + g * 512 + tid] = (bf16)f2bf(v * rstd); }
    AT_BARL();
}
__device__ __forceinline__ void ssd_dec_phase(LAS unsigned char* L, const bf16* XACT, const float* DTV, const float* a_log, const float* d_skip, const bf16* ZS, const float* h0, bf16* MIX, float* HOUT, int wave, int lane) {
    for (int u = blockIdx.x; u < 256; u += gridDim.x) ssd_dec_unit(L, XACT, DTV, a_log, d_skip, ZS, h0, u >> 1, u & 1, MIX, HOUT, wave, lane);
    asm volatile("s_waitcnt vmcnt(0) lgkmcnt(0)" ::: "memory");
}
__device__ __forceinline__ void ssd_norm_rows(bf16* MIX, const float* SSQG, int gw, int NGW, int lane) {
    for (int m = gw; m < NTOK; m += NGW) { const float r0 = 1.0f / sqrtf(SSQG[2 * m] * (1.f / 512.f) + EPS), r1 = 1.0f / sqrtf(SSQG[2 * m + 1] * (1.f / 512.f) + EPS);
        v4u* p = (v4u*)(MIX + (size_t)m * DMIX + 1024) + lane;
#pragma unroll
        for (int j = 0; j < 2; ++j) { v4u w = p[64 * j]; const float rs = j ? r1 : r0; unsigned* wp = (unsigned*)&w;
#pragma unroll
            for (int e = 0; e < 4; ++e) wp[e] = pk2(bf2f((unsigned short)(wp[e] & 0xffffu)) * rs, bf2f((unsigned short)(wp[e] >> 16)) * rs);
            p[64 * j] = w; } }
}
}
namespace pg8 {
#define PG8_LAS __attribute__((address_space(3)))
typedef unsigned short bf16_t;
typedef short bf16x8 __attribute__((ext_vector_type(8)));
typedef float f32x4 __attribute__((ext_vector_type(4)));
typedef unsigned u32x4 __attribute__((ext_vector_type(4)));
constexpr int BM = 256, BK = 64, HALF = 128, HTB = HALF * BK * 2  , STAGE_BYTES = 8 * HTB, NXCD = 8, WGM = 8;

__host__ __device__ __forceinline__ int lds_byte(int r, int c) { const int st = (r >> 4) * 2 + (c >> 5), rr = r & 15, cc = c & 31, ob = rr * 64 + cc * 2; return st * 1024 + (ob ^ (((ob >> 9) & 1) << 5)); }
__host__ __device__ __forceinline__ void stage_rc(int b, int& R, int& C) { const int st = b / 1024, sb = b % 1024, swz = sb ^ (((sb >> 9) & 1) << 5); R = (st >> 1) * 16 + swz / 64; C = (st & 1) * 32 + (swz % 64) / 2; }
__host__ __device__ __forceinline__ int perm32(int rho) { const int n = rho >> 4, i = rho & 15; return 8 * (i >> 2) + 4 * n + (i & 3); }

struct Unit { int pm, pn; };
struct Gemm { const bf16_t* A; const bf16_t* Bt; int M, N, K; };

struct StaticOrder {
    int nM, nN, nwg, G, c;
    __host__ __device__ void init(int M, int N, int G_, int c_) { nM = M / BM; nN = N / BM; nwg = nM * nN; G = G_; c = c_; }
    __host__ __device__ bool next(int i, Unit& u) const {
        const long L = (long)i * G + c; if (L >= nwg) return false;
        int wgid = (int)L; { const int q = nwg / NXCD, r = nwg % NXCD, xcd = wgid % NXCD, off = wgid / NXCD; wgid = (xcd < r ? xcd * (q + 1) : r * (q + 1) + (xcd - r) * q) + off; }
        const int nig = WGM * nN, gid = wgid / nig, fm = gid * WGM, gsz = (nM - fm) < WGM ? (nM - fm) : WGM;
        u.pm = fm + ((wgid % nig) % gsz); u.pn = (wgid % nig) / gsz; return true;
    }
    __device__ __forceinline__ void a_ready(const Unit&) const {}
    __device__ __forceinline__ void done(const Unit&) const {}
};

__device__ __forceinline__ unsigned cvt_pk_bf16(float lo, float hi) { unsigned r; asm volatile("v_cvt_pk_bf16_f32 %0, %1, %2" : "=v"(r) : "v"(lo), "v"(hi)); return r; }
typedef float f32x2 __attribute__((ext_vector_type(2)));
template <class Epi, class Sched, bool ALIGN_EPI = false, bool SP2 = false>
__device__ __forceinline__ void gemm_phase(PG8_LAS unsigned char* lds, const Gemm g, const Sched& S, const Epi& E, int wid_in) {
    int lane; asm volatile("v_mbcnt_lo_u32_b32 %0, -1, 0\n\tv_mbcnt_hi_u32_b32 %0, -1, %0" : "=v"(lane));
    const int wid = wid_in, tid = wid * 64 + lane, wr = wid >> 2, wc = wid & 3, fr = lane & 15, fq = lane >> 4;
    const int K = g.K, nt = K / BK;
    unsigned voffA[2], voffB[2];
#pragma unroll
    for (int i = 0; i < 2; ++i) { int R, C; stage_rc(tid * 16 + i * 8192, R, C); const int Rb = Epi::PERM ? ((R & ~31) + perm32(R & 31)) : R;
        voffA[i] = (unsigned)(R * K + C) * 2u; voffB[i] = (unsigned)(Rb * K + C) * 2u; }
    const size_t kstep = (size_t)(BK * 2);
    const size_t hstep = (size_t)HALF * K * 2;
    const size_t tstep = 2 * hstep;
    const unsigned ldsw = (unsigned)wid * 1024u;
    const int aoff = lds_byte(wr * 64 + fr, fq * 8), boff = lds_byte(wc * 32 + fr, fq * 8);
#define PG8_SA(b, h) (((b) * 2 + (h)) * HTB)
#define PG8_SB(b, h) ((4 + (b) * 2 + (h)) * HTB)
#define PG8_STAGE(bufoff, gbase, voff) do { _Pragma("unroll") for (int _i = 0; _i < 2; ++_i) { unsigned _vo = (voff)[_i]; asm volatile("" : "+v"(_vo));   \
        __builtin_amdgcn_global_load_lds((const unsigned*)((const char*)(gbase) + _vo), (PG8_LAS unsigned*)(lds + (bufoff) + ldsw + _i * 8192), 16, 0, 0); } } while (0)
#define PG8_LDA(dst, b, h) do { _Pragma("unroll") for (int m = 0; m < 4; ++m) _Pragma("unroll") for (int k = 0; k < 2; ++k) dst[m][k] = *(const PG8_LAS bf16x8*)(lds + PG8_SA(b, h) + aoff + m * 2048 + k * 1024); } while (0)
#define PG8_LDB(dst, b, h) do { _Pragma("unroll") for (int n = 0; n < 2; ++n) _Pragma("unroll") for (int k = 0; k < 2; ++k) dst[n][k] = *(const PG8_LAS bf16x8*)(lds + PG8_SB(b, h) + boff + n * 2048 + k * 1024); } while (0)
#define PG8_MMA(ai, bj, At, Bt) do { __builtin_amdgcn_s_setprio(1); _Pragma("unroll") for (int m = 0; m < 4; ++m) _Pragma("unroll") for (int n = 0; n < 2; ++n) _Pragma("unroll") for (int k = 0; k < 2; ++k) \
        acc[ai][bj][m][n] = __builtin_amdgcn_mfma_f32_16x16x32_bf16(Bt[n][k], At[m][k], acc[ai][bj][m][n], 0, 0, 0); __builtin_amdgcn_s_setprio(0); } while (0)
#define PG8_WAIT_V(n) asm volatile("s_waitcnt vmcnt(" #n ")" ::: "memory")
#define PG8_WAIT_L(n) asm volatile("s_waitcnt lgkmcnt(" #n ")" ::: "memory")
#define PG8_BAR __builtin_amdgcn_s_barrier()
#define PG8_SCHED __builtin_amdgcn_sched_barrier(0)
    Unit cur, nxt; int ui = 0;
    if (!S.next(0, cur)) return;
    f32x4 acc[2][2][4][2];
#pragma unroll
    for (int a = 0; a < 2; ++a)
#pragma unroll
        for (int b = 0; b < 2; ++b)
#pragma unroll
            for (int m = 0; m < 4; ++m)
#pragma unroll
                for (int n = 0; n < 2; ++n) acc[a][b][m][n] = (f32x4){0.f, 0.f, 0.f, 0.f};
    bf16x8 At[4][2], B0[2][2], B1[2][2];
    const char* cA = (const char*)g.A + (size_t)cur.pm * tstep; const char* cB = (const char*)g.Bt + (size_t)cur.pn * tstep;
    S.a_ready(cur);
    if constexpr (SP2) {
        PG8_STAGE(PG8_SB(0, 0), cB, voffB); PG8_STAGE(PG8_SB(0, 1), cB + hstep, voffB); PG8_STAGE(PG8_SA(0, 0), cA, voffA); PG8_STAGE(PG8_SA(0, 1), cA + hstep, voffA);
        if (wr == 1) PG8_BAR;
        PG8_WAIT_V(2); PG8_BAR;
        PG8_STAGE(PG8_SB(1, 0), cB + kstep, voffB); PG8_STAGE(PG8_SA(1, 0), cA + kstep, voffA); PG8_STAGE(PG8_SB(1, 1), cB + hstep + kstep, voffB);
        PG8_WAIT_V(6); PG8_BAR;
    } else {
        PG8_STAGE(PG8_SB(0, 0), cB, voffB); PG8_STAGE(PG8_SA(0, 0), cA, voffA); PG8_STAGE(PG8_SB(0, 1), cB + hstep, voffB); PG8_STAGE(PG8_SA(0, 1), cA + hstep, voffA);
        if (wr == 1) PG8_BAR;
        PG8_WAIT_V(4); PG8_BAR;
        PG8_STAGE(PG8_SB(1, 0), cB + kstep, voffB); PG8_STAGE(PG8_SA(1, 0), cA + kstep, voffA); PG8_STAGE(PG8_SB(1, 1), cB + hstep + kstep, voffB);
        PG8_WAIT_V(6); PG8_BAR;
    }
    for (;;) {
        const bool has_next = S.next(ui + 1, nxt);
        const char* nA = has_next ? (const char*)g.A + (size_t)nxt.pm * tstep : cA; const char* nB = has_next ? (const char*)g.Bt + (size_t)nxt.pn * tstep : cB;
        for (int t = 0; t < nt; t += 2) {
            const bool last = (t == nt - 2);
            const char* a1 = cA + (size_t)(t + 1) * kstep;
            const char* a2 = last ? nA : cA + (size_t)(t + 2) * kstep; const char* b2 = last ? nB : cB + (size_t)(t + 2) * kstep;
            const char* a3 = a2 + kstep; const char* b3 = b2 + kstep;
            if (last && has_next) S.a_ready(nxt);
            if constexpr (SP2) {
            PG8_LDB(B0, 0, 0); PG8_LDB(B1, 0, 1); PG8_SCHED; PG8_LDA(At, 0, 0); PG8_STAGE(PG8_SA(1, 1), a1 + hstep, voffA);
            PG8_WAIT_V(8); PG8_WAIT_L(0); PG8_BAR; PG8_MMA(0, 0, At, B0); PG8_MMA(0, 1, At, B1); PG8_BAR; PG8_SCHED;
            PG8_LDA(At, 0, 1); PG8_STAGE(PG8_SB(0, 0), b2, voffB); PG8_STAGE(PG8_SB(0, 1), b2 + hstep, voffB); PG8_STAGE(PG8_SA(0, 0), a2, voffA);
            PG8_WAIT_V(8); PG8_WAIT_L(0); PG8_BAR; PG8_MMA(1, 0, At, B0); PG8_MMA(1, 1, At, B1); PG8_BAR; PG8_SCHED;
            PG8_LDB(B0, 1, 0); PG8_LDB(B1, 1, 1); PG8_SCHED; PG8_LDA(At, 1, 0); PG8_STAGE(PG8_SA(0, 1), a2 + hstep, voffA);
            PG8_WAIT_V(8); PG8_WAIT_L(0); PG8_BAR; PG8_MMA(0, 0, At, B0); PG8_MMA(0, 1, At, B1); PG8_BAR; PG8_SCHED;
            PG8_LDA(At, 1, 1); PG8_STAGE(PG8_SB(1, 0), b3, voffB); PG8_STAGE(PG8_SB(1, 1), b3 + hstep, voffB); PG8_STAGE(PG8_SA(1, 0), a3, voffA);
            PG8_WAIT_V(8); PG8_WAIT_L(0); PG8_BAR; PG8_MMA(1, 0, At, B0); PG8_MMA(1, 1, At, B1); PG8_BAR; PG8_SCHED;
            } else {
            PG8_LDB(B0, 0, 0); PG8_SCHED; PG8_LDA(At, 0, 0); PG8_STAGE(PG8_SA(1, 1), a1 + hstep, voffA);
            PG8_WAIT_L(8); PG8_BAR; PG8_WAIT_L(0); PG8_MMA(0, 0, At, B0); PG8_BAR; PG8_SCHED;
            PG8_LDB(B1, 0, 1); PG8_STAGE(PG8_SB(0, 0), b2, voffB);
            PG8_BAR; PG8_WAIT_L(0); PG8_MMA(0, 1, At, B1); PG8_BAR;
            PG8_LDA(At, 0, 1); PG8_STAGE(PG8_SA(0, 0), a2, voffA);
            PG8_BAR; PG8_WAIT_L(0); PG8_MMA(1, 0, At, B0); PG8_BAR; PG8_SCHED;
            PG8_STAGE(PG8_SB(0, 1), b2 + hstep, voffB);
            PG8_WAIT_V(6); PG8_BAR; PG8_MMA(1, 1, At, B1); PG8_BAR;
            PG8_LDB(B0, 1, 0); PG8_SCHED; PG8_LDA(At, 1, 0); PG8_STAGE(PG8_SA(0, 1), a2 + hstep, voffA);
            PG8_WAIT_L(8); PG8_BAR; PG8_WAIT_L(0); PG8_MMA(0, 0, At, B0); PG8_BAR; PG8_SCHED;
            PG8_LDB(B1, 1, 1); PG8_STAGE(PG8_SB(1, 0), b3, voffB);
            PG8_BAR; PG8_WAIT_L(0); PG8_MMA(0, 1, At, B1); PG8_BAR;
            PG8_LDA(At, 1, 1); PG8_STAGE(PG8_SA(1, 0), a3, voffA);
            PG8_BAR; PG8_WAIT_L(0); PG8_MMA(1, 0, At, B0); PG8_BAR; PG8_SCHED;
            PG8_STAGE(PG8_SB(1, 1), b3 + hstep, voffB);
            PG8_WAIT_V(6); PG8_BAR; PG8_MMA(1, 1, At, B1); PG8_BAR;
            }
        }
        if constexpr (ALIGN_EPI) { if (wr == 0) PG8_BAR; }
        if constexpr (!Epi::AFTER_DRAIN) { E(acc, cur, wr, wc, fr, fq); S.done(cur); }
        if (!has_next) break;
#pragma unroll
        for (int a = 0; a < 2; ++a)
#pragma unroll
            for (int b = 0; b < 2; ++b)
#pragma unroll
                for (int m = 0; m < 4; ++m)
#pragma unroll
                    for (int n = 0; n < 2; ++n) acc[a][b][m][n] = (f32x4){0.f, 0.f, 0.f, 0.f};
        cur = nxt; cA = nA; cB = nB; ++ui;
        if constexpr (ALIGN_EPI) { if (wr == 1) PG8_BAR; }
    }
    PG8_WAIT_V(0);
    if constexpr (!ALIGN_EPI) { if (wr == 0) PG8_BAR; }
    PG8_BAR;
    if constexpr (Epi::AFTER_DRAIN) { E.fused(acc, cur, wr, wc, fr, fq, lds, wid, lane); S.done(cur); }
#undef PG8_SA
#undef PG8_SB
#undef PG8_STAGE
#undef PG8_LDA
#undef PG8_LDB
#undef PG8_MMA
#undef PG8_WAIT_V
#undef PG8_WAIT_L
#undef PG8_BAR
#undef PG8_SCHED
}
struct EpiF32Clip {
    static constexpr bool PERM = false, AFTER_DRAIN = false;
    float* O; int ldc, Mv, Nv;
    __device__ __forceinline__ void operator()(const f32x4 (&acc)[2][2][4][2], const Unit& u, int wr, int wc, int fr, int fq) const {
        { int l_; asm volatile("v_mbcnt_lo_u32_b32 %0, -1, 0\n\tv_mbcnt_hi_u32_b32 %0, -1, %0" : "=v"(l_)); fr = l_ & 15; fq = l_ >> 4; }
#pragma unroll
        for (int ai = 0; ai < 2; ++ai)
#pragma unroll
            for (int m = 0; m < 4; ++m) { const int row = u.pm * BM + ai * HALF + wr * 64 + m * 16 + fr; if (row >= Mv) continue;
#pragma unroll
                for (int bj = 0; bj < 2; ++bj)
#pragma unroll
                    for (int n = 0; n < 2; ++n) { const int col = u.pn * BM + bj * HALF + wc * 32 + n * 16 + 4 * fq; if (col < Nv) *(f32x4*)(O + (size_t)row * ldc + col) = acc[ai][bj][m][n]; } }
    }
};
struct EpiProj {
    static constexpr bool PERM = false, AFTER_DRAIN = false;
    bf16_t* QA; float* ssq; float* ckv_p; float* ckv_s; float* KR; bf16_t* ZA; bf16_t* ZS; bf16_t* XB; float* conv_p; float* conv_s; float* DT;
    __device__ __forceinline__ void operator()(const f32x4 (&acc)[2][2][4][2], const Unit& u, int wr, int wc, int fr, int fq) const {
        { int l_; asm volatile("v_mbcnt_lo_u32_b32 %0, -1, 0\n\tv_mbcnt_hi_u32_b32 %0, -1, %0" : "=v"(l_)); fr = l_ & 15; fq = l_ >> 4; }
        typedef unsigned u32x2 __attribute__((ext_vector_type(2)));
#pragma unroll
        for (int bj = 0; bj < 2; ++bj) { const int cb = u.pn * BM + bj * HALF + wc * 32;
            const int reg = cb < 384 ? 0 : cb < 640 ? 1 : cb < 704 ? 2 : cb < 1728 ? 3 : cb < 2752 ? 4 : cb < 4288 ? 5 : cb < 4304 ? 6 : 7;
            if (reg == 7) continue;
#pragma unroll
            for (int ai = 0; ai < 2; ++ai)
#pragma unroll
                for (int m = 0; m < 4; ++m) { const int row = u.pm * BM + ai * HALF + wr * 64 + m * 16 + fr; const bool rok = row < 16512; float ss = 0.f;
#pragma unroll
                    for (int n = 0; n < 2; ++n) { const int c = cb + n * 16 + 4 * fq; const f32x4 v = acc[ai][bj][m][n];
                        if (reg == 0) { ss += (v[0] * v[0] + v[1] * v[1]) + (v[2] * v[2] + v[3] * v[3]); if (rok) { u32x2 w; w.x = cvt_pk_bf16(v[0], v[1]); w.y = cvt_pk_bf16(v[2], v[3]); *(u32x2*)(QA + (size_t)row * 384 + c) = w; } }
                        else if (reg == 1) { if (rok) *(f32x4*)((row < 16384 ? ckv_p + (size_t)row * 256 : ckv_s + (size_t)(row - 16384) * 256) + (c - 384)) = v; }
                        else if (reg == 2) { if (rok) *(f32x4*)(KR + (size_t)row * 64 + (c - 640)) = v; }
                        else if (reg == 3 || reg == 4) { if (rok) { f32x4 g;
#pragma unroll
                                for (int e = 0; e < 4; ++e) g[e] = v[e] / (1.0f + __expf(-v[e]));
                                u32x2 w; w.x = cvt_pk_bf16(g[0], g[1]); w.y = cvt_pk_bf16(g[2], g[3]);
                                *(u32x2*)((reg == 3 ? ZA + (size_t)row * 1024 + (c - 704) : ZS + (size_t)row * 1024 + (c - 1728))) = w; } }
                        else if (reg == 5) { if (rok) { u32x2 w; w.x = cvt_pk_bf16(v[0], v[1]); w.y = cvt_pk_bf16(v[2], v[3]); *(u32x2*)(XB + (size_t)row * 1536 + (c - 2752)) = w;
                                if (row >= 16384) *(f32x4*)(conv_s + ((size_t)(row - 16384) * 3 + 2) * 1536 + (c - 2752)) = v;
                                else if ((row & 2047) >= 2045) *(f32x4*)(conv_p + ((size_t)(row >> 11) * 3 + ((row & 2047) - 2045)) * 1536 + (c - 2752)) = v; } }
                        else { if (rok && c < 4304) *(f32x4*)(DT + (size_t)row * 16 + (c - 4288)) = v; } }
                    if (reg == 0) { ss += __shfl_xor(ss, 16); ss += __shfl_xor(ss, 32); if (fq == 0 && rok) atomicAdd(ssq + row, ss); }
                    if (m & 1) asm volatile("" ::: "memory"); } }
    }
};
struct EpiQ {
    static constexpr bool PERM = true, AFTER_DRAIN = false;
    bf16_t* QB; const float* ssq; const float* tab; float qscale; int Mv;
    __device__ __forceinline__ void operator()(const f32x4 (&acc)[2][2][4][2], const Unit& u, int wr, int wc, int fr, int fq) const {
        { int l_; asm volatile("v_mbcnt_lo_u32_b32 %0, -1, 0\n\tv_mbcnt_hi_u32_b32 %0, -1, %0" : "=v"(l_)); fr = l_ & 15; fq = l_ >> 4; }
#pragma unroll
        for (int ai = 0; ai < 2; ++ai)
#pragma unroll
            for (int m = 0; m < 4; ++m) { const int row = u.pm * BM + ai * HALF + wr * 64 + m * 16 + fr; if (row >= Mv) continue;
                const float rs = qscale / sqrtf(ssq[row] * (1.f / 384.f) + 1e-6f); const int pidx = row < 16384 ? (row & 2047) : 2048;
#pragma unroll
                for (int bj = 0; bj < 2; ++bj) { const int cg = u.pn * BM + bj * HALF + wc * 32 + 8 * fq, h = cg / 320, cc = cg - h * 320;
                    const f32x4 v0 = acc[ai][bj][m][0] * rs, v1 = acc[ai][bj][m][1] * rs; bf16_t* dst = QB + (size_t)row * 2560 + h * 320;
                    if (cc < 256) { u32x4 w; w.x = cvt_pk_bf16(v0[0], v0[1]); w.y = cvt_pk_bf16(v0[2], v0[3]); w.z = cvt_pk_bf16(v1[0], v1[1]); w.w = cvt_pk_bf16(v1[2], v1[3]); *(u32x4*)(dst + cc) = w; }
                    else { const int j0 = (cc - 256) >> 1; const f32x4 c4 = *(const f32x4*)(tab + pidx * 64 + j0), s4 = *(const f32x4*)(tab + pidx * 64 + 32 + j0);
                        const float a0 = v0[0] * c4[0] - v0[1] * s4[0], b0 = v0[0] * s4[0] + v0[1] * c4[0], a1 = v0[2] * c4[1] - v0[3] * s4[1], b1 = v0[2] * s4[1] + v0[3] * c4[1];
                        const float a2 = v1[0] * c4[2] - v1[1] * s4[2], b2 = v1[0] * s4[2] + v1[1] * c4[2], a3 = v1[2] * c4[3] - v1[3] * s4[3], b3 = v1[2] * s4[3] + v1[3] * c4[3];
                        typedef unsigned u32x2 __attribute__((ext_vector_type(2)));
                        u32x2 wa, wb; wa.x = cvt_pk_bf16(a0, a1); wa.y = cvt_pk_bf16(a2, a3); wb.x = cvt_pk_bf16(b0, b1); wb.y = cvt_pk_bf16(b2, b3);
                        *(u32x2*)(dst + 256 + j0) = wa; *(u32x2*)(dst + 288 + j0) = wb; } }
                asm volatile("" ::: "memory"); }
    }
};
struct EpiOutSsq {
    static constexpr bool PERM = false, AFTER_DRAIN = false;
    float* O; float* ssq; int ldc, Mv;
    __device__ __forceinline__ void operator()(const f32x4 (&acc)[2][2][4][2], const Unit& u, int wr, int wc, int fr, int fq) const {
        { int l_; asm volatile("v_mbcnt_lo_u32_b32 %0, -1, 0\n\tv_mbcnt_hi_u32_b32 %0, -1, %0" : "=v"(l_)); fr = l_ & 15; fq = l_ >> 4; }
#pragma unroll
        for (int ai = 0; ai < 2; ++ai)
#pragma unroll
            for (int m = 0; m < 4; ++m) { const int row = u.pm * BM + ai * HALF + wr * 64 + m * 16 + fr; float s = 0.f;
#pragma unroll
                for (int bj = 0; bj < 2; ++bj)
#pragma unroll
                    for (int n = 0; n < 2; ++n) { const f32x4 v = acc[ai][bj][m][n]; s += (v[0] * v[0] + v[1] * v[1]) + (v[2] * v[2] + v[3] * v[3]);
                        if (row < Mv) *(f32x4*)(O + (size_t)row * ldc + u.pn * BM + bj * HALF + wc * 32 + n * 16 + 4 * fq) = v; }
                s += __shfl_xor(s, 16); s += __shfl_xor(s, 32);
                if (fq == 0 && row < Mv) atomicAdd(ssq + row, s); }
    }
};
}
constexpr int NWAVES = 8;
constexpr int LDS_BYTES = 147456;
constexpr int LDSCTL_OFF = 143360, MISC_OFF = LDSCTL_OFF + 320;
constexpr size_t WS_CTL = 0, CTL_ZERO_BYTES = 1u << 20;
constexpr int CW_BAR = 4096;
constexpr size_t WS_OUTP = (size_t)448 << 20;
struct Args { const void* in[22]; float* out; unsigned char* ws; int ph_lo, ph_hi; };

__global__ void __launch_bounds__(NWAVES * 64, 2) mega_fwd(Args args) {
    extern __shared__ __attribute__((aligned(16))) unsigned char lds[];
    LAS unsigned char* L = (LAS unsigned char*)lds;
    for (int u = threadIdx.x; u < (LDS_BYTES - LDSCTL_OFF) / 4; u += NWAVES * 64) ((LAS unsigned*)(L + LDSCTL_OFF))[u] = 0u;
    __syncthreads();
    unsigned* ctl = (unsigned*)(args.ws + WS_CTL);
    XcdBarrier bar = xcd_barrier_post(ctl + CW_BAR, (volatile LAS unsigned*)(L + MISC_OFF) + 8);
    const int lo = args.ph_lo, hi = args.ph_hi;
#define IN(k) (lo <= (k) && (k) < hi)
#define SEAM(k) do { if (IN(k) && IN((k) + 1)) xcd_barrier(bar); } while (0)
    using namespace nv;
    const float* x_p = (const float*)args.in[0]; const float* x_s = (const float*)args.in[1]; const float* cache_ckv = (const float*)args.in[2]; const float* cache_kr = (const float*)args.in[3];
    const float* state_conv = (const float*)args.in[4]; const float* state_ssm = (const float*)args.in[5]; const int* page_table = (const int*)args.in[6];
    const float* norm_pre = (const float*)args.in[7]; const float* w_in = (const float*)args.in[8]; const float* q_a_norm = (const float*)args.in[9]; const float* w_q_b = (const float*)args.in[10];
    const float* kv_a_norm = (const float*)args.in[11]; const float* w_uk = (const float*)args.in[12]; const float* w_uv = (const float*)args.in[13]; const float* conv_w = (const float*)args.in[14];
    const float* conv_b = (const float*)args.in[15]; const float* dt_bias = (const float*)args.in[16]; const float* a_log = (const float*)args.in[17]; const float* d_skip = (const float*)args.in[18];
    const float* ssm_norm = (const float*)args.in[19]; const float* w_out = (const float*)args.in[20]; const float* norm_post = (const float*)args.in[21];
    float* out = args.out;
    float* y_p = out; float* y_s = y_p + (size_t)NTOK * 1024; float* ckv_p = y_s + (size_t)DEC * 1024; float* kr_p = ckv_p + (size_t)NTOK * 256; float* conv_p = kr_p + (size_t)NTOK * 64;
    float* ssm_p = conv_p + (size_t)BATCH * 3 * CONVD; float* ckv_s = ssm_p + (size_t)BATCH * 16 * 64 * 128; float* kr_s = ckv_s + (size_t)DEC * 256; float* conv_s = kr_s + (size_t)DEC * 64;
    float* ssm_s = conv_s + (size_t)DEC * 3 * CONVD;
    unsigned char* ws = args.ws;
    mk::bf16* WIN = (mk::bf16*)(ws + mk::WS_WIN); mk::bf16* XN = (mk::bf16*)(ws + mk::WS_XN); mk::bf16* WQ = (mk::bf16*)(ws + mk::WS_WQ); float* TAB = (float*)(ws + mk::WS_TAB);
    mk::bf16* QA = (mk::bf16*)(ws + mk::WS_QA); mk::bf16* KB = (mk::bf16*)(ws + mk::WS_KB); float* DTV = (float*)(ws + mk::WS_DTV); mk::bf16* QB = (mk::bf16*)(ws + mk::WS_QB);
    mk::bf16* XACT = (mk::bf16*)(ws + mk::WS_XACT); mk::bf16* WOUT = (mk::bf16*)(ws + mk::WS_WOUT); mk::bf16* MIXB = (mk::bf16*)(ws + mk::WS_MIX); mk::bf16* WUVF = (mk::bf16*)(ws + at::WS_WUVF);
    float* KRR = (float*)(ws + mk::WS_KRR); float* DTR = (float*)(ws + mk::WS_DTR); mk::bf16* XBR = (mk::bf16*)(ws + mk::WS_XBR); mk::bf16* ZA = (mk::bf16*)(ws + mk::WS_ZA); mk::bf16* ZS = (mk::bf16*)(ws + mk::WS_ZS);
    float* SSQ = (float*)(ws + mk::CTL_SSQ); float* SSQ2 = (float*)(ws + mk::CTL_SSQ2); float* SSQG = (float*)(ws + mk::CTL_SSQG); float* OUTP = (float*)(ws + WS_OUTP);
    const int wave_s = __builtin_amdgcn_readfirstlane(threadIdx.x >> 6);
#define TID() ({ int l_; asm volatile("v_mbcnt_lo_u32_b32 %0, -1, 0\n\tv_mbcnt_hi_u32_b32 %0, -1, %0" : "=v"(l_)); wave_s * 64 + l_; })
    const int gw = blockIdx.x * NWAVES + wave_s, NGW = gridDim.x * NWAVES;

    if (IN(0)) {
        const int lane = TID() & 63; LAS float* scr = (LAS float*)(L + wave_s * 16384);
        for (int it = gw; it < 16 * (mk::N1P / 32); it += NGW) mk::p0_transpose_item(w_in, 1024, NPROJ, norm_pre, 0, WIN, 0, scr, it, mk::N1P / 32, lane);
        for (int it = gw; it < 32 * 32; it += NGW) mk::p0_transpose_item(w_out, 2048, 1024, ssm_norm, 1024, WOUT, 0, scr, it, 32, lane);
        for (int it = gw; it < 512; it += NGW) at::wuvf_item(w_uv, WUVF, it, lane);
        for (int it = gw; it < 2560; it += NGW) mk::wq_item(w_q_b, w_uk, q_a_norm, WQ, it, lane);
        for (int it = blockIdx.x * 512 + TID(); it < 2049 * 32; it += gridDim.x * 512) mk::tab_item(TAB, it);
        for (int m = gw; m < mk::MP; m += NGW) mk::xn_row(m < NTOK ? x_p + (size_t)m * 1024 : (m < MT ? x_s + (size_t)(m - NTOK) * 1024 : nullptr), XN + (size_t)m * 1024, lane);
    }
    SEAM(0);
    if (IN(1)) {
        pg8::Gemm g{(const pg8::bf16_t*)XN, (const pg8::bf16_t*)WIN, mk::MP, mk::N1P, 1024}; pg8::StaticOrder S; S.init(mk::MP, mk::N1P, gridDim.x, (int)blockIdx.x);
        pg8::EpiProj E{(pg8::bf16_t*)QA, SSQ, ckv_p, ckv_s, KRR, (pg8::bf16_t*)ZA, (pg8::bf16_t*)ZS, (pg8::bf16_t*)XBR, conv_p, conv_s, DTR};
        pg8::gemm_phase<pg8::EpiProj, pg8::StaticOrder, true, true>(L, g, S, E, wave_s);
    }
    SEAM(1);
    if (IN(2)) {
        { const int lane = TID() & 63;
          for (int m = gw; m < MT; m += NGW) mk::p2_row(m, lane, KRR, DTR, XBR, kv_a_norm, TAB, dt_bias, conv_w, conv_b, state_conv, KB, DTV, XACT, ckv_p, ckv_s, kr_p, kr_s, conv_s); }
        pg8::Gemm g{(const pg8::bf16_t*)QA, (const pg8::bf16_t*)WQ, mk::MP, 2560, 384}; pg8::StaticOrder S; S.init(mk::MP, 2560, gridDim.x, (int)blockIdx.x);
        pg8::EpiQ E{(pg8::bf16_t*)QB, SSQ, TAB, mk::QSCALE, MT};
        pg8::gemm_phase<pg8::EpiQ, pg8::StaticOrder, true, true>(L, g, S, E, wave_s);
    }
    SEAM(2);
    if (IN(3)) {
        __syncthreads();
        sd::ssd_phase(L, XACT, DTV, a_log, d_skip, ZS, MIXB, SSQG, ssm_p, wave_s, TID() & 63);
        __syncthreads();
        at::attn_phase(L, QB, KB, WUVF, ZA, MIXB, wave_s, TID() & 63);
        __syncthreads();
        dc::dec_phase(L, QB, KB, cache_ckv, cache_kr, page_table, ws, w_uv, ZA, MIXB, wave_s, TID() & 63);
        __syncthreads();
        sd::ssd_dec_phase(L, XACT, DTV, a_log, d_skip, ZS, state_ssm, MIXB, ssm_s, wave_s, TID() & 63);
    }
    SEAM(3);
    if (IN(4)) {
        sd::ssd_norm_rows(MIXB, SSQG, gw, NGW, TID() & 63);
        for (size_t i = (size_t)blockIdx.x * 512 + TID(); i < (size_t)(mk::MP - MT) * 1024; i += (size_t)gridDim.x * 512) ((unsigned*)MIXB)[(size_t)MT * 1024 + i] = 0u;
    }
    SEAM(4);
    if (IN(5)) {
        pg8::Gemm g{(const pg8::bf16_t*)MIXB, (const pg8::bf16_t*)WOUT, mk::MP, 1024, 2048}; pg8::StaticOrder S; S.init(mk::MP, 1024, gridDim.x, (int)blockIdx.x);
        pg8::EpiOutSsq E{OUTP, SSQ2, 1024, MT};
        pg8::gemm_phase<pg8::EpiOutSsq, pg8::StaticOrder, true, true>(L, g, S, E, wave_s);
    }
    SEAM(5);
    if (IN(6)) {
        const int lane = TID() & 63;
        for (int m = gw; m < MT; m += NGW) { const float rstd = 1.0f / sqrtf(SSQ2[m] * (1.f / 1024.f) + EPS);
            const float* xr = m < NTOK ? x_p + (size_t)m * 1024 : x_s + (size_t)(m - NTOK) * 1024; float* yr = m < NTOK ? y_p + (size_t)m * 1024 : y_s + (size_t)(m - NTOK) * 1024;
#pragma unroll
            for (int jj = 0; jj < 4; ++jj) { const int c = 4 * lane + 256 * jj; const mk::f32x4 o = *(const mk::f32x4*)(OUTP + (size_t)m * 1024 + c), xx = *(const mk::f32x4*)(xr + c), w = *(const mk::f32x4*)(norm_post + c);
                *(mk::f32x4*)(yr + c) = xx + o * rstd * w; } }
    }
#undef IN
#undef SEAM
}
constexpr int N_PHASES = 7;
#ifndef MK_PER_PHASE
#define MK_PER_PHASE 0
#endif
extern "C" void kernel_launch(void* const* d_in, const int* in_sizes, int n_in, void* d_out, int out_size, void* d_ws, size_t ws_size, hipStream_t stream) {
    static int grid = 0;
    if (grid == 0) {
        int dev = 0, cus = 0;
        if (hipGetDevice(&dev) != hipSuccess || hipDeviceGetAttribute(&cus, hipDeviceAttributeMultiprocessorCount, dev) != hipSuccess) { grid = -1; return; }
        if (hipFuncSetAttribute((const void*)mega_fwd, hipFuncAttributeMaxDynamicSharedMemorySize, LDS_BYTES) != hipSuccess) { fprintf(stderr, "kernel_launch: hipFuncSetAttribute failed\n"); grid = -1; return; }
        int per_cu = 0;
        if (hipOccupancyMaxActiveBlocksPerMultiprocessor(&per_cu, (const void*)mega_fwd, NWAVES * 64, LDS_BYTES) != hipSuccess || per_cu < 1) fprintf(stderr, "kernel_launch: occupancy query says %d\n", per_cu);
        (void)hipGetLastError();
        grid = cus;
    }
    if (grid < 0) return;
    (void)hipMemsetAsync((char*)d_ws + WS_CTL, 0, CTL_ZERO_BYTES, stream);
    Args a{};
    for (int i = 0; i < 22; ++i) a.in[i] = d_in[i];
    a.out = (float*)d_out; a.ws = (unsigned char*)d_ws;
#if MK_PER_PHASE
    for (int p = 0; p < N_PHASES; ++p) { a.ph_lo = p; a.ph_hi = p + 1; hipLaunchKernelGGL(mega_fwd, dim3(grid), dim3(NWAVES * 64), LDS_BYTES, stream, a); }
#else
    a.ph_lo = 0; a.ph_hi = N_PHASES;
    hipLaunchKernelGGL(mega_fwd, dim3(grid), dim3(NWAVES * 64), LDS_BYTES, stream, a);
#endif
}
```

Measured before the change: 1.332 ms.

## Rebalance phases, MFMA weight prep, software-pipeline attention and decode inner loops

Several independent changes land together. The folded q-weight product is now computed with fp32 MFMA tiles, and the preprocessing loops are staggered across waves. Paired-row RMSNorm and a run-based conv/norm step reuse the conv weights across 8 rows. The QK and PV loops in attention and decode get explicit software pipelining with sched_barrier, and attention work is statically load-balanced for a 256-block grid. The decode rows' output GEMM moves into the otherwise light norm phase on four blocks, with a half-M variant. This adds complexity and a risk of scheduling or correctness issues, for example the new DROWS handshake.

After: 1.105 ms. 1.21x faster.

```diff
diff --git a/kernel.hip b/kernel.hip
--- a/kernel.hip
+++ b/kernel.hip
@@ -307,6 +307,19 @@
 #pragma unroll
     for (int j = 0; j < 4; ++j) o8[64 * j] = (unsigned long long)pk2(v[j].x * rstd, v[j].y * rstd) | ((unsigned long long)pk2(v[j].z * rstd, v[j].w * rstd) << 32);
 }
+__device__ __forceinline__ void xn_row2(const float* xa, const float* xb, bf16* oa, bf16* ob, int lane) {
+    const GAS f32x4* ra = (const GAS f32x4*)xa + lane; const GAS f32x4* rb = (const GAS f32x4*)xb + lane;
+    f32x4 va[4], vb[4]; float sa = 0.f, sb = 0.f;
+#pragma unroll
+    for (int j = 0; j < 4; ++j) { va[j] = ra[64 * j]; vb[j] = rb[64 * j]; }
+#pragma unroll
+    for (int j = 0; j < 4; ++j) { sa += (va[j].x * va[j].x + va[j].y * va[j].y) + (va[j].z * va[j].z + va[j].w * va[j].w); sb += (vb[j].x * vb[j].x + vb[j].y * vb[j].y) + (vb[j].z * vb[j].z + vb[j].w * vb[j].w); }
+    const float ia = 1.f / sqrtf(wave_sum(sa) * (1.f / 1024.f) + EPS), ib = 1.f / sqrtf(wave_sum(sb) * (1.f / 1024.f) + EPS);
+    GAS unsigned long long* pa = (GAS unsigned long long*)oa + lane; GAS unsigned long long* pb = (GAS unsigned long long*)ob + lane;
+#pragma unroll
+    for (int j = 0; j < 4; ++j) { pa[64 * j] = (unsigned long long)pk2(va[j].x * ia, va[j].y * ia) | ((unsigned long long)pk2(va[j].z * ia, va[j].w * ia) << 32);
+                                  pb[64 * j] = (unsigned long long)pk2(vb[j].x * ib, vb[j].y * ib) | ((unsigned long long)pk2(vb[j].z * ib, vb[j].w * ib) << 32); }
+}
 }
 namespace mk {
 constexpr size_t WS_WQ = 12 * MiB;
@@ -328,15 +341,25 @@
 constexpr size_t CTL_SSQ = 65536;
 constexpr float QSCALE = 0.07216878364870322f * 1.4426950408889634f;
 __device__ __forceinline__ void tab_item(float* tab, int idx) { const int p = idx >> 5, j = idx & 31; float c, s; rope_cs(p < 2048 ? p : PAST, j, c, s); tab[p * 64 + j] = c; tab[p * 64 + 32 + j] = s; }
-__device__ __forceinline__ void wq_item(const float* w_q_b, const float* w_uk, const float* q_a_norm, bf16* WQ, int item, int lane) {
-    const int h = item / 320, cc = item % 320;
-#pragma unroll 1
-    for (int i = 0; i < 6; ++i) { const int k = lane + 64 * i; float a = 0.f;
-        if (cc < 256) { const f32x4* wr = (const f32x4*)(w_q_b + (size_t)k * 1536 + h * 192); const f32x4* ur = (const f32x4*)(w_uk + ((size_t)cc * 8 + h) * 128);
-#pragma unroll 8
-            for (int n = 0; n < 32; ++n) { const f32x4 x = wr[n], y = ur[n]; a += (x.x * y.x + x.y * y.y) + (x.z * y.z + x.w * y.w); } }
-        else { const int e = (cc - 256) & 1, j = (cc - 256) >> 1; a = w_q_b[(size_t)k * 1536 + h * 192 + 128 + 32 * e + j]; }
-        WQ[(size_t)item * 384 + k] = (bf16)f2bf(a * q_a_norm[k]); }
+__device__ __forceinline__ void wq_lat_item(const float* w_q_b, const float* w_uk, const float* q_a_norm, bf16* WQ, int item, int lane) {
+    typedef float f32x16_t __attribute__((ext_vector_type(16)));
+    const int rt = item & 7, kt = (item >> 3) % 12, h = item / 96, i31 = lane & 31, half = lane >> 5;
+    const f32x4* ap = (const f32x4*)(w_q_b + (size_t)(32 * kt + i31) * 1536 + h * 192 + 4 * half);
+    const f32x4* bp = (const f32x4*)(w_uk + ((size_t)(32 * rt + i31) * 8 + h) * 128 + 4 * half);
+    f32x16_t acc = (f32x16_t){};
+#pragma unroll 4
+    for (int j = 0; j < 16; ++j) { const f32x4 a = ap[2 * j], bq = bp[2 * j];
+        acc = __builtin_amdgcn_mfma_f32_32x32x2f32(a.x, bq.x, acc, 0, 0, 0); acc = __builtin_amdgcn_mfma_f32_32x32x2f32(a.y, bq.y, acc, 0, 0, 0);
+        acc = __builtin_amdgcn_mfma_f32_32x32x2f32(a.z, bq.z, acc, 0, 0, 0); acc = __builtin_amdgcn_mfma_f32_32x32x2f32(a.w, bq.w, acc, 0, 0, 0); }
+    bf16* dst = WQ + (size_t)(h * 320 + 32 * rt + i31) * 384 + 32 * kt + 4 * half;
+#pragma unroll
+    for (int g = 0; g < 4; ++g) { const f32x4 nq = *(const f32x4*)(q_a_norm + 32 * kt + 8 * g + 4 * half);
+        v2u w; w.x = pk2(acc[4 * g] * nq.x, acc[4 * g + 1] * nq.y); w.y = pk2(acc[4 * g + 2] * nq.z, acc[4 * g + 3] * nq.w); *(v2u*)(dst + 8 * g) = w; }
+}
+__device__ __forceinline__ void wq_rope_item(const float* w_q_b, const float* q_a_norm, bf16* WQ, int item, int lane) {
+    const int h = item >> 6, cc = item & 63, e = cc & 1, j = cc >> 1;
+#pragma unroll
+    for (int i = 0; i < 6; ++i) { const int k = lane + 64 * i; WQ[(size_t)(h * 320 + 256 + cc) * 384 + k] = (bf16)f2bf(w_q_b[(size_t)k * 1536 + h * 192 + 128 + 32 * e + j] * q_a_norm[k]); }
 }
 __device__ __forceinline__ float softplusf(float v) { return v > 20.f ? v : log1pf(expf(v)); }
 __device__ __forceinline__ float silu_fast(float v) { return v / (1.0f + __expf(-v)); }
@@ -383,6 +406,45 @@
         v4u pk; pk.x = pk2(o[0], o[1]); pk.y = pk2(o[2], o[3]); pk.z = pk2(o[4], o[5]); pk.w = pk2(o[6], o[7]);
         *(v4u*)(XACT + (size_t)row * CONVD + c0) = pk; }
 }
+__device__ __forceinline__ void unpack8(const v4u w, float (&x)[8]) {
+    x[0] = bf2f((unsigned short)(w.x & 0xffffu)); x[1] = bf2f((unsigned short)(w.x >> 16)); x[2] = bf2f((unsigned short)(w.y & 0xffffu)); x[3] = bf2f((unsigned short)(w.y >> 16));
+    x[4] = bf2f((unsigned short)(w.z & 0xffffu)); x[5] = bf2f((unsigned short)(w.z >> 16)); x[6] = bf2f((unsigned short)(w.w & 0xffffu)); x[7] = bf2f((unsigned short)(w.w >> 16)); }
+__device__ __forceinline__ void p2_run(int rr, int lane, const float* KRR, const float* DTR, const bf16* XBR, const float* kv_a_norm, const float* tab, const float* dt_bias, const float* conv_w, const float* conv_b,
+                                       bf16* KB, float* DTV, bf16* XACT, float* ckv_p, float* kr_p) {
+    const int row0 = 8 * rr, s0 = row0 % SEQ;
+    const f32x4 wn = *(const f32x4*)(kv_a_norm + 4 * lane);
+#pragma unroll 1
+    for (int i = 0; i < 3; ++i) {
+        const int c0 = 8 * lane + 512 * i; float cw[4][8], cb[8];
+#pragma unroll
+        for (int k = 0; k < 4; ++k) { const f32x4 a = *(const f32x4*)(conv_w + k * CONVD + c0), b2 = *(const f32x4*)(conv_w + k * CONVD + c0 + 4);
+            cw[k][0] = a.x; cw[k][1] = a.y; cw[k][2] = a.z; cw[k][3] = a.w; cw[k][4] = b2.x; cw[k][5] = b2.y; cw[k][6] = b2.z; cw[k][7] = b2.w; }
+        { const f32x4 a = *(const f32x4*)(conv_b + c0), b2 = *(const f32x4*)(conv_b + c0 + 4); cb[0] = a.x; cb[1] = a.y; cb[2] = a.z; cb[3] = a.w; cb[4] = b2.x; cb[5] = b2.y; cb[6] = b2.z; cb[7] = b2.w; }
+        float x0[8], x1[8], x2[8];
+        { const bool ok = s0 > 0; const bf16* src = XBR + (size_t)(row0 - 3) * CONVD + c0;
+          const v4u z4 = (v4u){0u, 0u, 0u, 0u}; unpack8(ok ? *(const v4u*)src : z4, x0); unpack8(ok ? *(const v4u*)(src + CONVD) : z4, x1); unpack8(ok ? *(const v4u*)(src + 2 * CONVD) : z4, x2); }
+        v4u cur[8];
+#pragma unroll
+        for (int r = 0; r < 8; ++r) cur[r] = *(const v4u*)(XBR + (size_t)(row0 + r) * CONVD + c0);
+#pragma unroll
+        for (int r = 0; r < 8; ++r) { float x3[8], o[8]; unpack8(cur[r], x3);
+#pragma unroll
+            for (int e = 0; e < 8; ++e) { const float a = cb[e] + x0[e] * cw[0][e] + x1[e] * cw[1][e] + x2[e] * cw[2][e] + x3[e] * cw[3][e]; o[e] = a / (1.0f + __expf(-a)); x0[e] = x1[e]; x1[e] = x2[e]; x2[e] = x3[e]; }
+            v4u pk; pk.x = pk2(o[0], o[1]); pk.y = pk2(o[2], o[3]); pk.z = pk2(o[4], o[5]); pk.w = pk2(o[6], o[7]);
+            *(v4u*)(XACT + (size_t)(row0 + r) * CONVD + c0) = pk; } }
+#pragma unroll 2
+    for (int r = 0; r < 8; ++r) { const int row = row0 + r, pidx = s0 + r;
+        {   float* dst = ckv_p + (size_t)row * 256;
+            const f32x4 v = *(const f32x4*)(dst + 4 * lane); const float ss = wave_sum((v.x * v.x + v.y * v.y) + (v.z * v.z + v.w * v.w));
+            const float rstd = 1.0f / sqrtf(ss * (1.f / 256.f) + EPS); const f32x4 o = v * rstd * wn;
+            *(f32x4*)(dst + 4 * lane) = o;
+            v2u pk; pk.x = pk2(o.x, o.y); pk.y = pk2(o.z, o.w); *(v2u*)(KB + (size_t)row * QK + 4 * lane) = pk; }
+        if (lane < 32) {
+            const float x1 = KRR[(size_t)row * 64 + lane], x2 = KRR[(size_t)row * 64 + 32 + lane], c = tab[pidx * 64 + lane], s = tab[pidx * 64 + 32 + lane];
+            const float a = x1 * c - x2 * s, b = x1 * s + x2 * c; float* dst = kr_p + (size_t)row * 64; dst[lane] = a; dst[32 + lane] = b;
+            KB[(size_t)row * QK + 256 + lane] = (bf16)f2bf(a); KB[(size_t)row * QK + 288 + lane] = (bf16)f2bf(b); }
+        if (lane < 16) DTV[(size_t)row * 16 + lane] = softplusf(DTR[(size_t)row * 16 + lane] + dt_bias[lane]); }
+}
 }
 namespace at {
 using namespace mk;
@@ -449,16 +511,23 @@
         if (t + 2 < NT) { const int nb = buf == 0 ? 2 : buf - 1; AT_DMA(t + 2, nb); }
         const unsigned kvb = (unsigned)buf * KVBUF;
         f32x16 sacc = (f32x16){};
-#pragma unroll
-        for (int g4 = 0; g4 < 5; ++g4) {
-            bf16x8 kf[4];
-#pragma unroll
-            for (int i = 0; i < 4; ++i) { const int ks = 4 * g4 + i;
-                if (ks < 16) kf[i] = *(const LAS bf16x8*)(size_t)(ka + kvb + (ks >> 3) * 8192 + 16 * ((unsigned)(2 * (ks & 7)) ^ wq));
-                else kf[i] = *(const LAS bf16x8*)(size_t)(kr + kvb + 16 * ((unsigned)(2 * (ks - 16)) ^ wr)); }
-#pragma unroll
-            for (int i = 0; i < 4; ++i) sacc = __builtin_amdgcn_mfma_f32_32x32x16_bf16(kf[i], qf[4 * g4 + i], sacc, 0, 0, 0);
-            asm volatile("" ::: "memory");
+        {
+#define AT_KLD(dst, g2) do { _Pragma("unroll") for (int i = 0; i < 2; ++i) { const int ks = 2 * (g2) + i; \
+                if (ks < 16) dst[i] = *(const LAS bf16x8*)(size_t)(ka + kvb + (ks >> 3) * 8192 + 16 * ((unsigned)(2 * (ks & 7)) ^ wq)); \
+                else dst[i] = *(const LAS bf16x8*)(size_t)(kr + kvb + 16 * ((unsigned)(2 * (ks - 16)) ^ wr)); } } while (0)
+#define AT_KMM(src, g2) do { _Pragma("unroll") for (int i = 0; i < 2; ++i) sacc = __builtin_amdgcn_mfma_f32_32x32x16_bf16(src[i], qf[2 * (g2) + i], sacc, 0, 0, 0); } while (0)
+#define AT_SB() __builtin_amdgcn_sched_barrier(0)
+            bf16x8 k0[2], k1[2], k2[2];
+            AT_KLD(k0, 0); AT_KLD(k1, 1); AT_SB();
+            AT_KLD(k2, 2); AT_SB(); AT_KMM(k0, 0); AT_SB();
+            AT_KLD(k0, 3); AT_SB(); AT_KMM(k1, 1); AT_SB();
+            AT_KLD(k1, 4); AT_SB(); AT_KMM(k2, 2); AT_SB();
+            AT_KLD(k2, 5); AT_SB(); AT_KMM(k0, 3); AT_SB();
+            AT_KLD(k0, 6); AT_SB(); AT_KMM(k1, 4); AT_SB();
+            AT_KLD(k1, 7); AT_SB(); AT_KMM(k2, 5); AT_SB();
+            AT_KLD(k2, 8); AT_SB(); AT_KMM(k0, 6); AT_SB();
+            AT_KLD(k0, 9); AT_SB(); AT_KMM(k1, 7); AT_SB();
+            AT_KMM(k2, 8); AT_SB(); AT_KMM(k0, 9); AT_SB();
         }
         if (t == NT - 1) {
             const int qg = q0 + ql, kb0 = 64 * t + 32 * kh + 4 * hh;
@@ -479,14 +548,17 @@
         bf16x8 pf[4];
 #pragma unroll
         for (int i = 0; i < 4; ++i) pf[i] = *(const LAS bf16x8*)(size_t)(pxr + 64 * (i >> 1) + 32 * (i & 1));
-#pragma unroll
-        for (int i = 0; i < 4; ++i) {
-            const unsigned vb = kvb + (unsigned)(((i >> 1) * 2 + kh) * 8192 + 4096 * (i & 1));
-#pragma unroll
-            for (int c = 0; c < 4; ++c) { const s16x4 lo = vtr((vbase[0] + vb) ^ (unsigned)(c << 6)), hi = vtr((vbase[1] + vb) ^ (unsigned)(c << 6));
-                const bf16x8 vf = (bf16x8){lo[0], lo[1], lo[2], lo[3], hi[0], hi[1], hi[2], hi[3]};
-                oacc[c] = __builtin_amdgcn_mfma_f32_32x32x16_bf16(vf, pf[i], oacc[c], 0, 0, 0); }
-            asm volatile("" ::: "memory");
+        {
+#define AT_VLD(lo, hi, n) do { const int i_ = (n) >> 2, c_ = (n) & 3; const unsigned vb_ = kvb + (unsigned)(((i_ >> 1) * 2 + kh) * 8192 + 4096 * (i_ & 1)); \
+                lo = vtr((vbase[0] + vb_) ^ (unsigned)(c_ << 6)); hi = vtr((vbase[1] + vb_) ^ (unsigned)(c_ << 6)); } while (0)
+#define AT_VMM(lo, hi, n) do { const bf16x8 vf_ = (bf16x8){lo[0], lo[1], lo[2], lo[3], hi[0], hi[1], hi[2], hi[3]}; oacc[(n) & 3] = __builtin_amdgcn_mfma_f32_32x32x16_bf16(vf_, pf[(n) >> 2], oacc[(n) & 3], 0, 0, 0); } while (0)
+            s16x4 la, ha, lb, hb;
+            AT_VLD(la, ha, 0); AT_SB();
+#pragma unroll
+            for (int n = 0; n < 16; n += 2) {
+                AT_VLD(lb, hb, n + 1); AT_SB(); AT_VMM(la, ha, n); AT_SB();
+                if (n + 2 < 16) { AT_VLD(la, ha, n + 2); AT_SB(); }
+                AT_VMM(lb, hb, n + 1); AT_SB(); }
         }
         const float m_new = fmaxf(m_ref, fmaxf(mx, mxp));
         if (__any(m_new != m_ref)) { const float al = __builtin_amdgcn_exp2f(m_ref - m_new); lsum *= al;
@@ -535,9 +607,17 @@
 #undef AT_DMA
 }
 __device__ __forceinline__ void attn_phase(LAS unsigned char* L, const bf16* QB, const bf16* KB, const bf16* WUVF, const bf16* ZA, bf16* MIX, int wave, int lane) {
-    for (int pi = blockIdx.x; pi < 512; pi += gridDim.x) { const int bh = pi >> 5, jp = pi & 31;
-        attn_unit(L, QB, KB, bh >> 1, bh & 1, 63 - jp, WUVF, ZA, MIX, wave, lane);
-        attn_unit(L, QB, KB, bh >> 1, bh & 1, jp, WUVF, ZA, MIX, wave, lane); }
+    const bool bal = gridDim.x == 256; const int c = blockIdx.x, lo = c < 128, i8 = c & 7;
+    const int n = bal ? (lo ? 3 : 5) : 2 * ((511 - c) / (int)gridDim.x + 1);
+#pragma unroll 1
+    for (int k = 0; k < n; ++k) {
+        int bh, j;
+        if (bal) { bh = (c & 127) >> 3;
+            if (lo) j = k == 0 ? 47 - i8 : k == 1 ? 16 + i8 : 24 + i8;
+            else j = k == 0 ? 63 - i8 : k == 1 ? i8 : k == 2 ? 55 - i8 : k == 3 ? 8 + i8 : 39 - i8; }
+        else { const int pi = c + (k >> 1) * (int)gridDim.x, jp = pi & 31; bh = pi >> 5; j = (k & 1) ? jp : 63 - jp; }
+        attn_unit(L, QB, KB, bh >> 1, bh & 1, j, WUVF, ZA, MIX, wave, lane);
+    }
     asm volatile("s_waitcnt vmcnt(0) lgkmcnt(0)" ::: "memory");
 }
 }
@@ -547,20 +627,21 @@
 constexpr size_t WS_PART = 300 * MiB;
 constexpr size_t CTL_DCNT = 65536 + 2 * 131072;
 constexpr int PREC = 260;
+constexpr size_t CTL_DROWS = 65536 + 2 * 131072 + 1024;
 typedef float f32x4n __attribute__((ext_vector_type(4)));
 __device__ __forceinline__ f32x4 ldnt(const float* p) { return __builtin_nontemporal_load((const f32x4*)p); }
 
 __device__ __forceinline__ void dec_unit(LAS unsigned char* L, const bf16* __restrict__ QB, const bf16* __restrict__ KB, const float* __restrict__ cache_ckv, const float* __restrict__ cache_kr,
-                                         const int* __restrict__ page_table, int b, int split, float* PART, unsigned* DCNT, const float* __restrict__ w_uv, const bf16* __restrict__ ZA, bf16* __restrict__ MIX, int wave, int lane) {
+                                         const int* __restrict__ page_table, int b, int split, float* PART, unsigned* DCNT, unsigned* DROWS, const float* __restrict__ w_uv, const bf16* __restrict__ ZA, bf16* __restrict__ MIX, int wave, int lane) {
     const int row = NTOK + b, ql = lane & 31, hh = lane >> 5;
     const unsigned lds0 = (unsigned)(size_t)L;
     { const int tid = wave * 64 + lane;
       for (int i = tid; i < 32 * 40; i += 512) { const int r = i / 40, c = i % 40; v4u v = (v4u){0u, 0u, 0u, 0u}; if (r < 8) v = *(const v4u*)(QB + (size_t)row * 2560 + r * 320 + 8 * c);
           *(LAS v4u*)(size_t)(lds0 + QS_OFF + r * QS_ROW + 16 * c) = v; } }
-    const int* pt = page_table + b * NPAGES + split * 32;
+    const int ptv = page_table[b * NPAGES + split * 32 + (lane & 31)];
     constexpr int NT = 64;
     f32x4 sa[10], sb[10];
-#define DC_LOAD(dst, t) do { const size_t _pg = (size_t)__builtin_amdgcn_readfirstlane(pt[(t) >> 1]); const size_t _k0 = _pg * PAGE + 64 * ((t) & 1) + 8 * wave; \
+#define DC_LOAD(dst, t) do { const size_t _pg = (size_t)(unsigned)__builtin_amdgcn_readlane(ptv, (t) >> 1); const size_t _k0 = _pg * PAGE + 64 * ((t) & 1) + 8 * wave; \
         _Pragma("unroll") for (int _i = 0; _i < 8; ++_i) dst[_i] = ldnt(cache_ckv + (_k0 + _i) * KVR + 4 * lane); \
         _Pragma("unroll") for (int _i = 0; _i < 2; ++_i) dst[8 + _i] = ldnt(cache_kr + _k0 * ROPE + 256 * _i + 4 * lane); } while (0)
     const int rbw = wave >> 2;
@@ -584,18 +665,28 @@
     f32x16 oacc = (f32x16){};
     float m_ref = 0.f, lsum = 0.f;
     DC_LOAD(sa, 0); DC_LOAD(sb, 1);
+#define DC_SB() __builtin_amdgcn_sched_barrier(0)
+#define DC_KLD(kd, qd, g2) do { _Pragma("unroll") for (int i = 0; i < 2; ++i) { const int ks = 2 * (g2) + i; qd[i] = *(const LAS bf16x8*)(size_t)(qsr + 32 * ks); \
+        if (ks < 16) kd[i] = *(const LAS bf16x8*)(size_t)(ka + kvb + (ks >> 3) * 8192 + 16 * ((unsigned)(2 * (ks & 7)) ^ wq)); \
+        else kd[i] = *(const LAS bf16x8*)(size_t)(kr + kvb + 16 * ((unsigned)(2 * (ks - 16)) ^ wr)); } } while (0)
+#define DC_KMM(kd, qd) do { _Pragma("unroll") for (int i = 0; i < 2; ++i) sacc = __builtin_amdgcn_mfma_f32_32x32x16_bf16(kd[i], qd[i], sacc, 0, 0, 0); } while (0)
 #define DC_TILE(src, t) do { const unsigned kvb = (unsigned)(((t) & 1) * KVBUF); \
         DC_WRITE(src, kvb); \
-        if ((t) + 2 < NT) DC_LOAD(src, (t) + 2); \
+        DC_LOAD(src, ((t) + 2 < NT ? (t) + 2 : NT - 1));   \
         AT_BARL(); \
         float mx = 0.f; \
         if (wave < 2) { f32x16 sacc = (f32x16){}; \
-            _Pragma("unroll") for (int g4 = 0; g4 < 5; ++g4) { bf16x8 kf[4], qv[4]; \
-                _Pragma("unroll") for (int i = 0; i < 4; ++i) { const int ks = 4 * g4 + i; qv[i] = *(const LAS bf16x8*)(size_t)(qsr + 32 * ks); \
-                    if (ks < 16) kf[i] = *(const LAS bf16x8*)(size_t)(ka + kvb + (ks >> 3) * 8192 + 16 * ((unsigned)(2 * (ks & 7)) ^ wq)); \
-                    else kf[i] = *(const LAS bf16x8*)(size_t)(kr + kvb + 16 * ((unsigned)(2 * (ks - 16)) ^ wr)); } \
-                _Pragma("unroll") for (int i = 0; i < 4; ++i) sacc = __builtin_amdgcn_mfma_f32_32x32x16_bf16(kf[i], qv[i], sacc, 0, 0, 0); \
-                asm volatile("" ::: "memory"); } \
+            bf16x8 k0[2], k1[2], k2[2], q0[2], q1[2], q2[2]; \
+            DC_KLD(k0, q0, 0); DC_KLD(k1, q1, 1); DC_SB(); \
+            DC_KLD(k2, q2, 2); DC_SB(); DC_KMM(k0, q0); DC_SB(); \
+            DC_KLD(k0, q0, 3); DC_SB(); DC_KMM(k1, q1); DC_SB(); \
+            DC_KLD(k1, q1, 4); DC_SB(); DC_KMM(k2, q2); DC_SB(); \
+            DC_KLD(k2, q2, 5); DC_SB(); DC_KMM(k0, q0); DC_SB(); \
+            DC_KLD(k0, q0, 6); DC_SB(); DC_KMM(k1, q1); DC_SB(); \
+            DC_KLD(k1, q1, 7); DC_SB(); DC_KMM(k2, q2); DC_SB(); \
+            DC_KLD(k2, q2, 8); DC_SB(); DC_KMM(k0, q0); DC_SB(); \
+            DC_KLD(k0, q0, 9); DC_SB(); DC_KMM(k1, q1); DC_SB(); \
+            DC_KMM(k2, q2); DC_SB(); DC_KMM(k0, q0); DC_SB(); \
             mx = sacc[0]; \
             _Pragma("unroll") for (int r = 1; r < 16; ++r) mx = fmaxf(mx, sacc[r]); \
             mx = fmaxf(mx, __shfl_xor(mx, 32)); \
@@ -619,10 +710,12 @@
     AT_BARL();
     float* pr = PART + ((size_t)(b * 2 + split) * 8) * PREC;
     if (ql < 8) { float* ph = pr + ql * PREC;
-        if (wave == 0 && hh == 0) { ph[0] = m_ref; ph[1] = LB[ql] + LB[32 + ql]; }
-#pragma unroll
-        for (int g = 0; g < 4; ++g) *(f32x4*)(ph + 4 + 32 * wave + 8 * g + 4 * hh) = (f32x4){oacc[4 * g], oacc[4 * g + 1], oacc[4 * g + 2], oacc[4 * g + 3]}; }
-    __threadfence();
+        typedef unsigned long long u64;
+        if (wave == 0 && hh == 0) __hip_atomic_store((u64*)ph, ((u64)__float_as_uint(LB[ql] + LB[32 + ql]) << 32) | (u64)__float_as_uint(m_ref), __ATOMIC_RELAXED, __HIP_MEMORY_SCOPE_AGENT);
+#pragma unroll
+        for (int g = 0; g < 4; ++g) { u64* d = (u64*)(ph + 4 + 32 * wave + 8 * g + 4 * hh);
+            __hip_atomic_store(d, ((u64)__float_as_uint(oacc[4 * g + 1]) << 32) | (u64)__float_as_uint(oacc[4 * g]), __ATOMIC_RELAXED, __HIP_MEMORY_SCOPE_AGENT);
+            __hip_atomic_store(d + 1, ((u64)__float_as_uint(oacc[4 * g + 3]) << 32) | (u64)__float_as_uint(oacc[4 * g + 2]), __ATOMIC_RELAXED, __HIP_MEMORY_SCOPE_AGENT); } }
     asm volatile("s_waitcnt vmcnt(0) lgkmcnt(0)\n\ts_barrier" ::: "memory");
     LAS unsigned* flag = (LAS unsigned*)(L + DFLAG_OFF);
     if (wave == 0 && lane == 0) { const unsigned old = __hip_atomic_fetch_add(DCNT + b, 1u, __ATOMIC_RELAXED, __HIP_MEMORY_SCOPE_AGENT); *flag = old; }
@@ -656,9 +749,12 @@
 #undef DC_LOAD
 #undef DC_WRITE
 #undef DC_TILE
+#undef DC_KLD
+#undef DC_KMM
+#undef DC_SB
 }
 __device__ __forceinline__ void dec_phase(LAS unsigned char* L, const bf16* QB, const bf16* KB, const float* cache_ckv, const float* cache_kr, const int* page_table, unsigned char* ws, const float* w_uv, const bf16* ZA, bf16* MIX, int wave, int lane) {
-    for (int u = blockIdx.x; u < 256; u += gridDim.x) dec_unit(L, QB, KB, cache_ckv, cache_kr, page_table, u >> 1, u & 1, (float*)(ws + WS_PART), (unsigned*)(ws + CTL_DCNT), w_uv, ZA, MIX, wave, lane);
+    for (int u = blockIdx.x; u < 256; u += gridDim.x) dec_unit(L, QB, KB, cache_ckv, cache_kr, page_table, u >> 1, u & 1, (float*)(ws + WS_PART), (unsigned*)(ws + CTL_DCNT), (unsigned*)(ws + CTL_DROWS), w_uv, ZA, MIX, wave, lane);
 }
 }
 namespace sd {
@@ -770,7 +866,7 @@
     asm volatile("s_waitcnt vmcnt(0) lgkmcnt(0)" ::: "memory");
 }
 __device__ __forceinline__ void ssd_dec_unit(LAS unsigned char* L, const bf16* __restrict__ XACT, const float* __restrict__ DTV, const float* __restrict__ a_log, const float* __restrict__ d_skip, const bf16* __restrict__ ZS,
-                                             const float* __restrict__ h0, int b, int g, bf16* __restrict__ MIX, float* __restrict__ HOUT, int wave, int lane) {
+                                             const float* __restrict__ h0, int b, int g, bf16* __restrict__ MIX, float* __restrict__ HOUT, unsigned* DROWS, int wave, int lane) {
     const int hd = g * 8 + wave, row = NTOK + b, n4 = lane & 31, pr = lane >> 5;
     const bf16* xr = XACT + (size_t)row * CONVD;
     const float dt = DTV[(size_t)row * 16 + hd], dec = expf(-expf(a_log[hd]) * dt);
@@ -799,8 +895,8 @@
       MIX[(size_t)row * DMIX + 1024 + g * 512 + tid] = (bf16)f2bf(v * rstd); }
     AT_BARL();
 }
-__device__ __forceinline__ void ssd_dec_phase(LAS unsigned char* L, const bf16* XACT, const float* DTV, const float* a_log, const float* d_skip, const bf16* ZS, const float* h0, bf16* MIX, float* HOUT, int wave, int lane) {
-    for (int u = blockIdx.x; u < 256; u += gridDim.x) ssd_dec_unit(L, XACT, DTV, a_log, d_skip, ZS, h0, u >> 1, u & 1, MIX, HOUT, wave, lane);
+__device__ __forceinline__ void ssd_dec_phase(LAS unsigned char* L, const bf16* XACT, const float* DTV, const float* a_log, const float* d_skip, const bf16* ZS, const float* h0, bf16* MIX, float* HOUT, unsigned* DROWS, int wave, int lane) {
+    for (int u = blockIdx.x; u < 256; u += gridDim.x) ssd_dec_unit(L, XACT, DTV, a_log, d_skip, ZS, h0, u >> 1, u & 1, MIX, HOUT, DROWS, wave, lane);
     asm volatile("s_waitcnt vmcnt(0) lgkmcnt(0)" ::: "memory");
 }
 __device__ __forceinline__ void ssd_norm_rows(bf16* MIX, const float* SSQG, int gw, int NGW, int lane) {
@@ -843,7 +939,7 @@
 
 __device__ __forceinline__ unsigned cvt_pk_bf16(float lo, float hi) { unsigned r; asm volatile("v_cvt_pk_bf16_f32 %0, %1, %2" : "=v"(r) : "v"(lo), "v"(hi)); return r; }
 typedef float f32x2 __attribute__((ext_vector_type(2)));
-template <class Epi, class Sched, bool ALIGN_EPI = false, bool SP2 = false>
+template <class Epi, class Sched, bool ALIGN_EPI = false, bool SP2 = false, bool HALF_M = false>
 __device__ __forceinline__ void gemm_phase(PG8_LAS unsigned char* lds, const Gemm g, const Sched& S, const Epi& E, int wid_in) {
     int lane; asm volatile("v_mbcnt_lo_u32_b32 %0, -1, 0\n\tv_mbcnt_hi_u32_b32 %0, -1, %0" : "=v"(lane));
     const int wid = wid_in, tid = wid * 64 + lane, wr = wid >> 2, wc = wid & 3, fr = lane & 15, fq = lane >> 4;
@@ -909,11 +1005,11 @@
             PG8_LDB(B0, 0, 0); PG8_LDB(B1, 0, 1); PG8_SCHED; PG8_LDA(At, 0, 0); PG8_STAGE(PG8_SA(1, 1), a1 + hstep, voffA);
             PG8_WAIT_V(8); PG8_WAIT_L(0); PG8_BAR; PG8_MMA(0, 0, At, B0); PG8_MMA(0, 1, At, B1); PG8_BAR; PG8_SCHED;
             PG8_LDA(At, 0, 1); PG8_STAGE(PG8_SB(0, 0), b2, voffB); PG8_STAGE(PG8_SB(0, 1), b2 + hstep, voffB); PG8_STAGE(PG8_SA(0, 0), a2, voffA);
-            PG8_WAIT_V(8); PG8_WAIT_L(0); PG8_BAR; PG8_MMA(1, 0, At, B0); PG8_MMA(1, 1, At, B1); PG8_BAR; PG8_SCHED;
+            PG8_WAIT_V(8); PG8_WAIT_L(0); PG8_BAR; if constexpr (!HALF_M) { PG8_MMA(1, 0, At, B0); PG8_MMA(1, 1, At, B1); } PG8_BAR; PG8_SCHED;
             PG8_LDB(B0, 1, 0); PG8_LDB(B1, 1, 1); PG8_SCHED; PG8_LDA(At, 1, 0); PG8_STAGE(PG8_SA(0, 1), a2 + hstep, voffA);
             PG8_WAIT_V(8); PG8_WAIT_L(0); PG8_BAR; PG8_MMA(0, 0, At, B0); PG8_MMA(0, 1, At, B1); PG8_BAR; PG8_SCHED;
             PG8_LDA(At, 1, 1); PG8_STAGE(PG8_SB(1, 0), b3, voffB); PG8_STAGE(PG8_SB(1, 1), b3 + hstep, voffB); PG8_STAGE(PG8_SA(1, 0), a3, voffA);
-            PG8_WAIT_V(8); PG8_WAIT_L(0); PG8_BAR; PG8_MMA(1, 0, At, B0); PG8_MMA(1, 1, At, B1); PG8_BAR; PG8_SCHED;
+            PG8_WAIT_V(8); PG8_WAIT_L(0); PG8_BAR; if constexpr (!HALF_M) { PG8_MMA(1, 0, At, B0); PG8_MMA(1, 1, At, B1); } PG8_BAR; PG8_SCHED;
             } else {
             PG8_LDB(B0, 0, 0); PG8_SCHED; PG8_LDA(At, 0, 0); PG8_STAGE(PG8_SA(1, 1), a1 + hstep, voffA);
             PG8_WAIT_L(8); PG8_BAR; PG8_WAIT_L(0); PG8_MMA(0, 0, At, B0); PG8_BAR; PG8_SCHED;
@@ -1049,6 +1145,12 @@
                 s += __shfl_xor(s, 16); s += __shfl_xor(s, 32);
                 if (fq == 0 && row < Mv) atomicAdd(ssq + row, s); }
     }
+};
+struct OneUnit {
+    int pm, pn;
+    __device__ __forceinline__ bool next(int i, Unit& u) const { if (i != 0) return false; u.pm = pm; u.pn = pn; return true; }
+    __device__ __forceinline__ void a_ready(const Unit&) const {}
+    __device__ __forceinline__ void done(const Unit&) const {}
 };
 }
 constexpr int NWAVES = 8;
@@ -1093,11 +1195,16 @@
     if (IN(0)) {
         const int lane = TID() & 63; LAS float* scr = (LAS float*)(L + wave_s * 16384);
         for (int it = gw; it < 16 * (mk::N1P / 32); it += NGW) mk::p0_transpose_item(w_in, 1024, NPROJ, norm_pre, 0, WIN, 0, scr, it, mk::N1P / 32, lane);
-        for (int it = gw; it < 32 * 32; it += NGW) mk::p0_transpose_item(w_out, 2048, 1024, ssm_norm, 1024, WOUT, 0, scr, it, 32, lane);
-        for (int it = gw; it < 512; it += NGW) at::wuvf_item(w_uv, WUVF, it, lane);
-        for (int it = gw; it < 2560; it += NGW) mk::wq_item(w_q_b, w_uk, q_a_norm, WQ, it, lane);
+        for (int it = (gw + NGW - 128) % NGW; it < 32 * 32; it += NGW) mk::p0_transpose_item(w_out, 2048, 1024, ssm_norm, 1024, WOUT, 0, scr, it, 32, lane);
+        for (int it = (gw + NGW - 1152) % NGW; it < 512; it += NGW) at::wuvf_item(w_uv, WUVF, it, lane);
+        for (int it = (gw + NGW - 1664) % NGW; it < 768; it += NGW) mk::wq_lat_item(w_q_b, w_uk, q_a_norm, WQ, it, lane);
+        for (int it = (gw + NGW - 400) % NGW; it < 512; it += NGW) mk::wq_rope_item(w_q_b, q_a_norm, WQ, it, lane);
         for (int it = blockIdx.x * 512 + TID(); it < 2049 * 32; it += gridDim.x * 512) mk::tab_item(TAB, it);
-        for (int m = gw; m < mk::MP; m += NGW) mk::xn_row(m < NTOK ? x_p + (size_t)m * 1024 : (m < MT ? x_s + (size_t)(m - NTOK) * 1024 : nullptr), XN + (size_t)m * 1024, lane);
+        for (size_t i = (size_t)blockIdx.x * 512 + TID(); i < (size_t)(mk::MP - MT) * 1024; i += (size_t)gridDim.x * 512) ((unsigned*)MIXB)[(size_t)MT * 1024 + i] = 0u;
+        for (int m = gw; m < NTOK; m += 2 * NGW) { const int m2 = m + NGW;
+            if (m2 < NTOK) mk::xn_row2(x_p + (size_t)m * 1024, x_p + (size_t)m2 * 1024, XN + (size_t)m * 1024, XN + (size_t)m2 * 1024, lane);
+            else mk::xn_row(x_p + (size_t)m * 1024, XN + (size_t)m * 1024, lane); }
+        for (int m = NTOK + gw; m < mk::MP; m += NGW) mk::xn_row(m < MT ? x_s + (size_t)(m - NTOK) * 1024 : nullptr, XN + (size_t)m * 1024, lane);
     }
     SEAM(0);
     if (IN(1)) {
@@ -1108,13 +1215,15 @@
     SEAM(1);
     if (IN(2)) {
         { const int lane = TID() & 63;
-          for (int m = gw; m < MT; m += NGW) mk::p2_row(m, lane, KRR, DTR, XBR, kv_a_norm, TAB, dt_bias, conv_w, conv_b, state_conv, KB, DTV, XACT, ckv_p, ckv_s, kr_p, kr_s, conv_s); }
+          for (int rr = gw; rr < NTOK / 8; rr += NGW) mk::p2_run(rr, lane, KRR, DTR, XBR, kv_a_norm, TAB, dt_bias, conv_w, conv_b, KB, DTV, XACT, ckv_p, kr_p);
+          for (int m = NTOK + gw; m < MT; m += NGW) mk::p2_row(m, lane, KRR, DTR, XBR, kv_a_norm, TAB, dt_bias, conv_w, conv_b, state_conv, KB, DTV, XACT, ckv_p, ckv_s, kr_p, kr_s, conv_s); }
         pg8::Gemm g{(const pg8::bf16_t*)QA, (const pg8::bf16_t*)WQ, mk::MP, 2560, 384}; pg8::StaticOrder S; S.init(mk::MP, 2560, gridDim.x, (int)blockIdx.x);
         pg8::EpiQ E{(pg8::bf16_t*)QB, SSQ, TAB, mk::QSCALE, MT};
         pg8::gemm_phase<pg8::EpiQ, pg8::StaticOrder, true, true>(L, g, S, E, wave_s);
     }
     SEAM(2);
     if (IN(3)) {
+        unsigned* DROWS = (unsigned*)(ws + dc::CTL_DROWS);
         __syncthreads();
         sd::ssd_phase(L, XACT, DTV, a_log, d_skip, ZS, MIXB, SSQG, ssm_p, wave_s, TID() & 63);
         __syncthreads();
@@ -1122,16 +1231,19 @@
         __syncthreads();
         dc::dec_phase(L, QB, KB, cache_ckv, cache_kr, page_table, ws, w_uv, ZA, MIXB, wave_s, TID() & 63);
         __syncthreads();
-        sd::ssd_dec_phase(L, XACT, DTV, a_log, d_skip, ZS, state_ssm, MIXB, ssm_s, wave_s, TID() & 63);
+        sd::ssd_dec_phase(L, XACT, DTV, a_log, d_skip, ZS, state_ssm, MIXB, ssm_s, DROWS, wave_s, TID() & 63);
     }
     SEAM(3);
     if (IN(4)) {
-        sd::ssd_norm_rows(MIXB, SSQG, gw, NGW, TID() & 63);
-        for (size_t i = (size_t)blockIdx.x * 512 + TID(); i < (size_t)(mk::MP - MT) * 1024; i += (size_t)gridDim.x * 512) ((unsigned*)MIXB)[(size_t)MT * 1024 + i] = 0u;
+        if ((int)blockIdx.x >= (int)gridDim.x - 4) {
+            pg8::Gemm g{(const pg8::bf16_t*)MIXB, (const pg8::bf16_t*)WOUT, mk::MP, 1024, 2048}; pg8::OneUnit S{64, (int)blockIdx.x - ((int)gridDim.x - 4)};
+            pg8::EpiOutSsq E{OUTP, SSQ2, 1024, MT};
+            pg8::gemm_phase<pg8::EpiOutSsq, pg8::OneUnit, true, true, true>(L, g, S, E, wave_s);
+        } else { const int nb = (int)gridDim.x - 4; sd::ssd_norm_rows(MIXB, SSQG, blockIdx.x * NWAVES + wave_s, nb * NWAVES, TID() & 63); }
     }
     SEAM(4);
     if (IN(5)) {
-        pg8::Gemm g{(const pg8::bf16_t*)MIXB, (const pg8::bf16_t*)WOUT, mk::MP, 1024, 2048}; pg8::StaticOrder S; S.init(mk::MP, 1024, gridDim.x, (int)blockIdx.x);
+        pg8::Gemm g{(const pg8::bf16_t*)MIXB, (const pg8::bf16_t*)WOUT, NTOK, 1024, 2048}; pg8::StaticOrder S; S.init(NTOK, 1024, gridDim.x, (int)blockIdx.x);
         pg8::EpiOutSsq E{OUTP, SSQ2, 1024, MT};
         pg8::gemm_phase<pg8::EpiOutSsq, pg8::StaticOrder, true, true>(L, g, S, E, wave_s);
     }
```
